# Kernel tuning notes

Measured on AMD Instinct MI355X. Metric: run time of the kernel, lower is better.

Reference implementation:

```python
"""One inference step (DEPTH layers) of a hybrid decoder with parallel head groups.

Each layer: adaLN-modulated sandwich-RMSNorm token-mixing sub-layer whose mixing width
(D_MODEL) is split into two parallel head groups fed by ONE combined input projection:
  * mLSTM matrix memory (4 heads x 128), exponential input gate, sigmoid forget gate,
    running-max stabiliser, chunkwise-parallel form with exact per-token causality;
  * multi-scale causal pooling mixer (4 channel groups x 128, trailing windows 2/4/8/16,
    cumulative-sum form, mean minus token, per-group linear map, per-channel scale);
concatenated into ONE output projection; then an adaLN-modulated sandwich-RMSNorm
squared-ReLU MLP (hidden 4*D_MODEL).

Inputs:
  x_prompt (BATCH, SEQ, D_MODEL), x_sample (DEC_BATCH, DEC_SEQ, D_MODEL)
  c_prompt (BATCH, D_MODEL), c_sample (DEC_BATCH, D_MODEL)
  state_C (DEPTH, DEC_BATCH, H, HEAD_DIM, HEAD_DIM)  stabilised mLSTM matrix memory (k x v)
  state_n (DEPTH, DEC_BATCH, H, HEAD_DIM)            stabilised mLSTM normaliser
  state_m (DEPTH, DEC_BATCH, H)                      running-max stabiliser
  state_pool (DEPTH, DEC_BATCH, 15, POOL_WIDTH)      last 15 pooling-input rows
  weights (leading DEPTH axis).
Output tuple:
  (y_prompt (BATCH,SEQ,D_MODEL), y_sample (DEC_BATCH,DEC_SEQ,D_MODEL),
   C_prompt (DEPTH,BATCH,H,HD,HD), n_prompt (DEPTH,BATCH,H,HD), m_prompt (DEPTH,BATCH,H),
   pool_prompt (DEPTH,BATCH,15,POOL_WIDTH),
   C_sample (DEPTH,DEC_BATCH,H,HD,HD), n_sample (DEPTH,DEC_BATCH,H,HD), m_sample (DEPTH,DEC_BATCH,H),
   pool_sample (DEPTH,DEC_BATCH,15,POOL_WIDTH))
"""
import jax, jax.numpy as jnp
from jax import lax

D_MODEL = 1024
BATCH = 8
SEQ = 2048
DEPTH = 1
DEC_BATCH = 128
DEC_SEQ = 1
PAST_LEN = 16384

MIX_WIDTH = D_MODEL
MLSTM_WIDTH = MIX_WIDTH // 2
POOL_WIDTH = MIX_WIDTH - MLSTM_WIDTH
N_HEADS = 4
HEAD_DIM = MLSTM_WIDTH // N_HEADS
POOL_WINDOWS = (2, 4, 8, 16)
N_POOL_GROUPS = len(POOL_WINDOWS)
POOL_GROUP_DIM = POOL_WIDTH // N_POOL_GROUPS
POOL_BUF = max(POOL_WINDOWS) - 1
D_FF = 4 * D_MODEL
CHUNK = 64
EPS = 1e-6
IN_COLS = 4 * MLSTM_WIDTH + 2 * N_HEADS + POOL_WIDTH


def _rmsnorm(x, g):
    xf = x.astype(jnp.float32)
    y = xf * lax.rsqrt(jnp.mean(xf * xf, axis=-1, keepdims=True) + EPS)
    return y * g.astype(jnp.float32)


def _mlstm_chunk(carry, xs):
    C0, n0, m0 = carry
    q, k, v, logf, ig = xs
    L = q.shape[2]
    b = jnp.cumsum(logf, axis=-1)
    causal = jnp.tril(jnp.ones((L, L), dtype=bool))
    dmat = b[..., :, None] - b[..., None, :] + ig[..., None, :]
    dmat = jnp.where(causal, dmat, -jnp.inf)
    g = b + m0[..., None]
    m = jnp.maximum(g, jnp.max(dmat, axis=-1))
    w = jnp.exp(dmat - m[..., None])
    a = jnp.exp(g - m)
    s = jnp.einsum('bhtd,bhsd->bhts', q, k) * w
    num = a[..., None] * jnp.einsum('bhtd,bhde->bhte', q, C0) + jnp.einsum('bhts,bhse->bhte', s, v)
    den = a * jnp.einsum('bhtd,bhd->bht', q, n0) + jnp.sum(s, axis=-1)
    h = num / jnp.maximum(jnp.abs(den), jnp.exp(-m))[..., None]
    mL = m[..., -1]
    aL = jnp.exp(g[..., -1] - mL)
    wL = jnp.exp(b[..., -1:] - b + ig - mL[..., None])
    C1 = aL[..., None, None] * C0 + jnp.einsum('bhs,bhsd,bhse->bhde', wL, k, v)
    n1 = aL[..., None] * n0 + jnp.einsum('bhs,bhsd->bhd', wL, k)
    return (C1, n1, mL), h


def _mlstm_sequence(q, k, v, logf, ig, C0, n0, m0):
    B, H, L, Dh = q.shape
    lc = CHUNK if L % CHUNK == 0 else L
    nc = L // lc

    def to_chunks(t):
        t = t.reshape(t.shape[:2] + (nc, lc) + t.shape[3:])
        return jnp.moveaxis(t, 2, 0)

    xs = (to_chunks(q), to_chunks(k), to_chunks(v), to_chunks(logf), to_chunks(ig))
    (C1, n1, m1), h = lax.scan(_mlstm_chunk, (C0, n0, m0), xs)
    h = jnp.moveaxis(h, 0, 2).reshape(B, H, L, Dh)
    return h, C1, n1, m1


def _pool_mixer(u, buf, pos0, w_pool, pool_scale):
    B, L, P = u.shape
    ext = jnp.concatenate([buf.astype(jnp.float32), u], axis=1)
    cs = jnp.cumsum(ext, axis=1)
    cs = jnp.pad(cs, ((0, 0), (1, 0), (0, 0)))
    pos = (pos0 + jnp.arange(L)).astype(jnp.float32)
    means = []
    for gi, win in enumerate(POOL_WINDOWS):
        sl = slice(gi * POOL_GROUP_DIM, (gi + 1) * POOL_GROUP_DIM)
        end = cs[:, POOL_BUF + 1:, sl]
        start = cs[:, POOL_BUF + 1 - win:POOL_BUF + 1 - win + L, sl]
        cnt = jnp.minimum(pos + 1.0, float(win))[None, :, None]
        means.append((end - start) / cnt)
    pooled = jnp.concatenate(means, axis=-1) - u
    pooled = pooled.reshape(B, L, N_POOL_GROUPS, POOL_GROUP_DIM)
    out = jnp.einsum('blgc,gcd->blgd', pooled, w_pool.astype(jnp.float32)).reshape(B, L, P)
    return out * pool_scale.astype(jnp.float32), ext[:, -POOL_BUF:]


def _layer(x, c, C0, n0, m0, buf, pos0, w_ada, b_ada, g_pre1, g_post1, w_in, b_ig, b_fg,
           g_head, w_pool, pool_scale, w_out, g_pre2, g_post2, w_up, w_down):
    dt = x.dtype
    B, L, _ = x.shape
    f32 = jnp.float32
    mod = jnp.einsum('bd,de->be', jax.nn.silu(c.astype(f32)), w_ada.astype(f32)) + b_ada.astype(f32)
    sh1, sc1, ga1, sh2, sc2, ga2 = jnp.split(mod[:, None, :], 6, axis=-1)

    hn = (_rmsnorm(x, g_pre1) * (1.0 + sc1) + sh1).astype(dt)
    z = jnp.einsum('bld,de->ble', hn, w_in).astype(f32)
    Wm = MLSTM_WIDTH
    q, k, v, o = z[..., :Wm], z[..., Wm:2 * Wm], z[..., 2 * Wm:3 * Wm], z[..., 3 * Wm:4 * Wm]
    ig = z[..., 4 * Wm:4 * Wm + N_HEADS] + b_ig.astype(f32)
    fg = z[..., 4 * Wm + N_HEADS:4 * Wm + 2 * N_HEADS] + b_fg.astype(f32)
    u = z[..., 4 * Wm + 2 * N_HEADS:]

    def heads(t):
        return t.reshape(B, L, N_HEADS, HEAD_DIM).transpose(0, 2, 1, 3)

    qh, kh, vh = heads(q), heads(k) * (HEAD_DIM ** -0.5), heads(v)
    logf = jax.nn.log_sigmoid(fg).transpose(0, 2, 1)
    igh = ig.transpose(0, 2, 1)
    h, C1, n1, m1 = _mlstm_sequence(qh, kh, vh, logf, igh, C0.astype(f32), n0.astype(f32), m0.astype(f32))
    h = h.transpose(0, 2, 1, 3)
    h = _rmsnorm(h, g_head) * jax.nn.sigmoid(heads(o).transpose(0, 2, 1, 3))
    h = h.reshape(B, L, Wm)

    p_out, buf1 = _pool_mixer(u, buf, pos0, w_pool, pool_scale)
    mix = jnp.concatenate([h, p_out], axis=-1).astype(dt)
    mix = jnp.einsum('blm,md->bld', mix, w_out)
    x = (x.astype(f32) + ga1 * _rmsnorm(mix, g_post1)).astype(dt)

    hn2 = (_rmsnorm(x, g_pre2) * (1.0 + sc2) + sh2).astype(dt)
    f = jnp.square(jax.nn.relu(jnp.einsum('bld,df->blf', hn2, w_up)))
    f = jnp.einsum('blf,fd->bld', f, w_down)
    x = (x.astype(f32) + ga2 * _rmsnorm(f, g_post2)).astype(dt)
    return x, C1, n1, m1, buf1


def setup_inputs(seed: int = 0) -> dict:
    key = jax.random.key(seed)
    ks = jax.random.split(key, 24)
    nrm = jax.random.normal
    f32 = jnp.float32
    d = {}
    d['x_prompt'] = nrm(ks[0], (BATCH, SEQ, D_MODEL), f32)
    d['x_sample'] = nrm(ks[1], (DEC_BATCH, DEC_SEQ, D_MODEL), f32)
    d['c_prompt'] = nrm(ks[2], (BATCH, D_MODEL), f32)
    d['c_sample'] = nrm(ks[3], (DEC_BATCH, D_MODEL), f32)
    d['state_C'] = nrm(ks[4], (DEPTH, DEC_BATCH, N_HEADS, HEAD_DIM, HEAD_DIM), f32) * HEAD_DIM ** -0.5
    d['state_n'] = nrm(ks[5], (DEPTH, DEC_BATCH, N_HEADS, HEAD_DIM), f32) * 0.5
    d['state_m'] = nrm(ks[6], (DEPTH, DEC_BATCH, N_HEADS), f32)
    d['state_pool'] = nrm(ks[7], (DEPTH, DEC_BATCH, POOL_BUF, POOL_WIDTH), f32)
    d['w_ada'] = nrm(ks[8], (DEPTH, D_MODEL, 6 * D_MODEL), f32) * D_MODEL ** -0.5
    d['b_ada'] = nrm(ks[9], (DEPTH, 6 * D_MODEL), f32) * 0.02
    d['g_pre1'] = 1.0 + 0.05 * nrm(ks[10], (DEPTH, D_MODEL), f32)
    d['g_post1'] = 1.0 + 0.05 * nrm(ks[11], (DEPTH, D_MODEL), f32)
    d['w_in'] = nrm(ks[12], (DEPTH, D_MODEL, IN_COLS), f32) * D_MODEL ** -0.5
    d['b_ig'] = 0.1 * nrm(ks[13], (DEPTH, N_HEADS), f32)
    d['b_fg'] = jnp.linspace(3.0, 6.0, N_HEADS, dtype=f32)[None, :] + 0.1 * nrm(ks[14], (DEPTH, N_HEADS), f32)
    d['g_head'] = 1.0 + 0.05 * nrm(ks[15], (DEPTH, HEAD_DIM), f32)
    d['w_pool'] = nrm(ks[16], (DEPTH, N_POOL_GROUPS, POOL_GROUP_DIM, POOL_GROUP_DIM), f32) * POOL_GROUP_DIM ** -0.5
    d['pool_scale'] = 0.5 + 0.1 * nrm(ks[17], (DEPTH, POOL_WIDTH), f32)
    d['w_out'] = nrm(ks[18], (DEPTH, MIX_WIDTH, D_MODEL), f32) * MIX_WIDTH ** -0.5
    d['g_pre2'] = 1.0 + 0.05 * nrm(ks[19], (DEPTH, D_MODEL), f32)
    d['g_post2'] = 1.0 + 0.05 * nrm(ks[20], (DEPTH, D_MODEL), f32)
    d['w_up'] = nrm(ks[21], (DEPTH, D_MODEL, D_FF), f32) * D_MODEL ** -0.5
    d['w_down'] = nrm(ks[22], (DEPTH, D_FF, D_MODEL), f32) * D_FF ** -0.5
    return d


def reference(x_prompt, x_sample, c_prompt, c_sample, state_C, state_n, state_m, state_pool,
              w_ada, b_ada, g_pre1, g_post1, w_in, b_ig, b_fg, g_head, w_pool, pool_scale,
              w_out, g_pre2, g_post2, w_up, w_down):
    f32 = jnp.float32
    xp, xs = x_prompt, x_sample
    Cp_l, np_l, mp_l, pp_l = [], [], [], []
    Cs_l, ns_l, ms_l, ps_l = [], [], [], []
    for l in range(DEPTH):
        w = (w_ada[l], b_ada[l], g_pre1[l], g_post1[l], w_in[l], b_ig[l], b_fg[l], g_head[l],
             w_pool[l], pool_scale[l], w_out[l], g_pre2[l], g_post2[l], w_up[l], w_down[l])
        C0 = jnp.zeros((BATCH, N_HEADS, HEAD_DIM, HEAD_DIM), f32)
        n0 = jnp.zeros((BATCH, N_HEADS, HEAD_DIM), f32)
        m0 = jnp.zeros((BATCH, N_HEADS), f32)
        b0 = jnp.zeros((BATCH, POOL_BUF, POOL_WIDTH), f32)
        xp, Cp, npv, mp, pp = _layer(xp, c_prompt, C0, n0, m0, b0, 0, *w)
        xs, Cs, nsv, ms, ps = _layer(xs, c_sample, state_C[l], state_n[l], state_m[l], state_pool[l], PAST_LEN, *w)
        Cp_l.append(Cp.astype(x_prompt.dtype)); np_l.append(npv.astype(x_prompt.dtype))
        mp_l.append(mp.astype(x_prompt.dtype)); pp_l.append(pp.astype(x_prompt.dtype))
        Cs_l.append(Cs.astype(state_C.dtype)); ns_l.append(nsv.astype(state_n.dtype))
        ms_l.append(ms.astype(state_m.dtype)); ps_l.append(ps.astype(state_pool.dtype))
    return (xp, xs,
            jnp.stack(Cp_l), jnp.stack(np_l), jnp.stack(mp_l), jnp.stack(pp_l),
            jnp.stack(Cs_l), jnp.stack(ns_l), jnp.stack(ms_l), jnp.stack(ps_l))
```

## Files before the change

### kernel.hip

```cpp
#include <hip/hip_runtime.h>
#include <hip/hip_cooperative_groups.h>
#include <cstdio>
#include <cstdint>
namespace cg = cooperative_groups;
namespace pg8 {
#define PG8_LAS __attribute__((address_space(3)))
typedef unsigned short bf16_t;
typedef short bf16x8 __attribute__((ext_vector_type(8)));
typedef float f32x4 __attribute__((ext_vector_type(4)));
typedef unsigned u32x4 __attribute__((ext_vector_type(4)));
constexpr int BM = 256, BK = 64, HALF = 128, HTB = HALF * BK * 2  , STAGE_BYTES = 8 * HTB, NXCD = 8, WGM = 8;

__host__ __device__ __forceinline__ int lds_byte(int r, int c) { const int st = (r >> 4) * 2 + (c >> 5), rr = r & 15, cc = c & 31, ob = rr * 64 + cc * 2; return st * 1024 + (ob ^ (((ob >> 9) & 1) << 5)); }
__host__ __device__ __forceinline__ void stage_rc(int b, int& R, int& C) { const int st = b / 1024, sb = b % 1024, swz = sb ^ (((sb >> 9) & 1) << 5); R = (st >> 1) * 16 + swz / 64; C = (st & 1) * 32 + (swz % 64) / 2; }
__host__ __device__ __forceinline__ int perm32(int rho) { const int n = rho >> 4, i = rho & 15; return 8 * (i >> 2) + 4 * n + (i & 3); }

struct Unit { int pm, pn; };
struct Gemm { const bf16_t* A; const bf16_t* Bt; int M, N, K; };

struct StaticOrder {
    int nM, nN, nwg, G, c;
    __host__ __device__ void init(int M, int N, int G_, int c_) { nM = M / BM; nN = N / BM; nwg = nM * nN; G = G_; c = c_; }
    __host__ __device__ bool next(int i, Unit& u) const {
        const long L = (long)i * G + c; if (L >= nwg) return false;
        int wgid = (int)L; { const int q = nwg / NXCD, r = nwg % NXCD, xcd = wgid % NXCD, off = wgid / NXCD; wgid = (xcd < r ? xcd * (q + 1) : r * (q + 1) + (xcd - r) * q) + off; }
        const int nig = WGM * nN, gid = wgid / nig, fm = gid * WGM, gsz = (nM - fm) < WGM ? (nM - fm) : WGM;
        u.pm = fm + ((wgid % nig) % gsz); u.pn = (wgid % nig) / gsz; return true;
    }
    __device__ __forceinline__ void a_ready(const Unit&) const {}
    __device__ __forceinline__ void done(const Unit&) const {}
};

__device__ __forceinline__ unsigned cvt_pk_bf16(float lo, float hi) { unsigned r; asm volatile("v_cvt_pk_bf16_f32 %0, %1, %2" : "=v"(r) : "v"(lo), "v"(hi)); return r; }
template <int ACT  > struct EpiB16 {
    static constexpr bool PERM = true, AFTER_DRAIN = false;
    bf16_t* O; int ldc;
    __device__ __forceinline__ void operator()(const f32x4 (&acc)[2][2][4][2], const Unit& u, int wr, int wc, int fr, int fq) const {
        const int row0 = u.pm * BM + wr * 64 + fr; const int col0 = u.pn * BM + wc * 32 + 8 * fq;
#pragma unroll
        for (int ai = 0; ai < 2; ++ai)
#pragma unroll
            for (int m = 0; m < 4; ++m) { bf16_t* rowp = O + (size_t)(row0 + ai * HALF + m * 16) * ldc + col0;
#pragma unroll
                for (int bj = 0; bj < 2; ++bj) { f32x4 v0 = acc[ai][bj][m][0], v1 = acc[ai][bj][m][1];
                    if (ACT == 1) {
#pragma unroll
                        for (int i = 0; i < 4; ++i) { float a = fmaxf(v0[i], 0.f), b = fmaxf(v1[i], 0.f); v0[i] = a * a; v1[i] = b * b; } }
                    u32x4 w; w.x = cvt_pk_bf16(v0[0], v0[1]); w.y = cvt_pk_bf16(v0[2], v0[3]); w.z = cvt_pk_bf16(v1[0], v1[1]); w.w = cvt_pk_bf16(v1[2], v1[3]);
                    *(u32x4*)(rowp + bj * HALF) = w; } }
    }
};
struct EpiF32 {
    static constexpr bool PERM = false, AFTER_DRAIN = false;
    float* O; int ldc;
    __device__ __forceinline__ void operator()(const f32x4 (&acc)[2][2][4][2], const Unit& u, int wr, int wc, int fr, int fq) const {
#pragma unroll
        for (int ai = 0; ai < 2; ++ai)
#pragma unroll
            for (int m = 0; m < 4; ++m) { float* rowp = O + (size_t)(u.pm * BM + ai * HALF + wr * 64 + m * 16 + fr) * ldc + u.pn * BM + wc * 32 + 4 * fq;
#pragma unroll
                for (int bj = 0; bj < 2; ++bj)
#pragma unroll
                    for (int n = 0; n < 2; ++n) *(f32x4*)(rowp + bj * HALF + n * 16) = acc[ai][bj][m][n]; }
    }
};
struct EpiB16CM {
    static constexpr bool PERM = true, AFTER_DRAIN = false;
    bf16_t* O; int R;
    __device__ __forceinline__ void operator()(const f32x4 (&acc)[2][2][4][2], const Unit& u, int wr, int wc, int fr, int fq) const {
        const int row0 = u.pm * BM + wr * 64 + fr; const int col0 = u.pn * BM + wc * 32 + 8 * fq;
#pragma unroll
        for (int bj = 0; bj < 2; ++bj) { bf16_t* pl = O + ((size_t)((col0 + bj * HALF) >> 3) * R + row0) * 8;
#pragma unroll
            for (int ai = 0; ai < 2; ++ai)
#pragma unroll
                for (int m = 0; m < 4; ++m) { const f32x4 v0 = acc[ai][bj][m][0], v1 = acc[ai][bj][m][1];
                    u32x4 w; w.x = cvt_pk_bf16(v0[0], v0[1]); w.y = cvt_pk_bf16(v0[2], v0[3]); w.z = cvt_pk_bf16(v1[0], v1[1]); w.w = cvt_pk_bf16(v1[2], v1[3]);
                    *(u32x4*)(pl + (size_t)(ai * HALF + m * 16) * 8) = w; } }
    }
};
template <class Epi, class Sched, bool ALIGN_EPI = false, bool SP2 = false>
__device__ __forceinline__ void gemm_phase(PG8_LAS unsigned char* lds, const Gemm g, const Sched& S, const Epi& E) {
    const int tid = threadIdx.x, wid = __builtin_amdgcn_readfirstlane(tid >> 6), lane = tid & 63, wr = wid >> 2, wc = wid & 3, fr = lane & 15, fq = lane >> 4;
    const int K = g.K, nt = K / BK;
    unsigned voffA[2], voffB[2];
#pragma unroll
    for (int i = 0; i < 2; ++i) { int R, C; stage_rc(tid * 16 + i * 8192, R, C); const int Rb = Epi::PERM ? ((R & ~31) + perm32(R & 31)) : R;
        voffA[i] = (unsigned)(R * K + C) * 2u; voffB[i] = (unsigned)(Rb * K + C) * 2u; }
    const size_t kstep = (size_t)(BK * 2);
    const size_t hstep = (size_t)HALF * K * 2;
    const size_t tstep = 2 * hstep;
    const unsigned ldsw = (unsigned)wid * 1024u;
    const int aoff = lds_byte(wr * 64 + fr, fq * 8), boff = lds_byte(wc * 32 + fr, fq * 8);
#define PG8_SA(b, h) (((b) * 2 + (h)) * HTB)
#define PG8_SB(b, h) ((4 + (b) * 2 + (h)) * HTB)
#define PG8_STAGE(bufoff, gbase, voff) do { _Pragma("unroll") for (int _i = 0; _i < 2; ++_i) \
        __builtin_amdgcn_global_load_lds((const unsigned*)((const char*)(gbase) + (voff)[_i]), (PG8_LAS unsigned*)(lds + (bufoff) + ldsw + _i * 8192), 16, 0, 0); } while (0)
#define PG8_LDA(dst, b, h) do { _Pragma("unroll") for (int m = 0; m < 4; ++m) _Pragma("unroll") for (int k = 0; k < 2; ++k) dst[m][k] = *(const PG8_LAS bf16x8*)(lds + PG8_SA(b, h) + aoff + m * 2048 + k * 1024); } while (0)
#define PG8_LDB(dst, b, h) do { _Pragma("unroll") for (int n = 0; n < 2; ++n) _Pragma("unroll") for (int k = 0; k < 2; ++k) dst[n][k] = *(const PG8_LAS bf16x8*)(lds + PG8_SB(b, h) + boff + n * 2048 + k * 1024); } while (0)
#define PG8_MMA(ai, bj, At, Bt) do { __builtin_amdgcn_s_setprio(1); _Pragma("unroll") for (int m = 0; m < 4; ++m) _Pragma("unroll") for (int n = 0; n < 2; ++n) _Pragma("unroll") for (int k = 0; k < 2; ++k) \
        acc[ai][bj][m][n] = __builtin_amdgcn_mfma_f32_16x16x32_bf16(Bt[n][k], At[m][k], acc[ai][bj][m][n], 0, 0, 0); __builtin_amdgcn_s_setprio(0); } while (0)
#define PG8_WAIT_V(n) asm volatile("s_waitcnt vmcnt(" #n ")" ::: "memory")
#define PG8_WAIT_L(n) asm volatile("s_waitcnt lgkmcnt(" #n ")" ::: "memory")
#define PG8_BAR __builtin_amdgcn_s_barrier()
#define PG8_SCHED __builtin_amdgcn_sched_barrier(0)
    Unit cur, nxt; int ui = 0;
    if (!S.next(0, cur)) return;
    f32x4 acc[2][2][4][2];
#pragma unroll
    for (int a = 0; a < 2; ++a)
#pragma unroll
        for (int b = 0; b < 2; ++b)
#pragma unroll
            for (int m = 0; m < 4; ++m)
#pragma unroll
                for (int n = 0; n < 2; ++n) acc[a][b][m][n] = (f32x4){0.f, 0.f, 0.f, 0.f};
    bf16x8 At[4][2], B0[2][2], B1[2][2];
    const char* cA = (const char*)g.A + (size_t)cur.pm * tstep; const char* cB = (const char*)g.Bt + (size_t)cur.pn * tstep;
    S.a_ready(cur);
    if constexpr (SP2) {
        PG8_STAGE(PG8_SB(0, 0), cB, voffB); PG8_STAGE(PG8_SB(0, 1), cB + hstep, voffB); PG8_STAGE(PG8_SA(0, 0), cA, voffA); PG8_STAGE(PG8_SA(0, 1), cA + hstep, voffA);
        if (wr == 1) PG8_BAR;
        PG8_WAIT_V(2); PG8_BAR;
        PG8_STAGE(PG8_SB(1, 0), cB + kstep, voffB); PG8_STAGE(PG8_SA(1, 0), cA + kstep, voffA); PG8_STAGE(PG8_SB(1, 1), cB + hstep + kstep, voffB);
        PG8_WAIT_V(6); PG8_BAR;
    } else {
        PG8_STAGE(PG8_SB(0, 0), cB, voffB); PG8_STAGE(PG8_SA(0, 0), cA, voffA); PG8_STAGE(PG8_SB(0, 1), cB + hstep, voffB); PG8_STAGE(PG8_SA(0, 1), cA + hstep, voffA);
        if (wr == 1) PG8_BAR;
        PG8_WAIT_V(4); PG8_BAR;
        PG8_STAGE(PG8_SB(1, 0), cB + kstep, voffB); PG8_STAGE(PG8_SA(1, 0), cA + kstep, voffA); PG8_STAGE(PG8_SB(1, 1), cB + hstep + kstep, voffB);
        PG8_WAIT_V(6); PG8_BAR;
    }
    for (;;) {
        const bool has_next = S.next(ui + 1, nxt);
        const char* nA = has_next ? (const char*)g.A + (size_t)nxt.pm * tstep : cA; const char* nB = has_next ? (const char*)g.Bt + (size_t)nxt.pn * tstep : cB;
        for (int t = 0; t < nt; t += 2) {
            const bool last = (t == nt - 2);
            const char* a1 = cA + (size_t)(t + 1) * kstep;
            const char* a2 = last ? nA : cA + (size_t)(t + 2) * kstep; const char* b2 = last ? nB : cB + (size_t)(t + 2) * kstep;
            const char* a3 = a2 + kstep; const char* b3 = b2 + kstep;
            if (last && has_next) S.a_ready(nxt);
            if constexpr (SP2) {
            PG8_LDB(B0, 0, 0); PG8_LDB(B1, 0, 1); PG8_SCHED; PG8_LDA(At, 0, 0); PG8_STAGE(PG8_SA(1, 1), a1 + hstep, voffA);
            PG8_WAIT_V(8); PG8_WAIT_L(0); PG8_BAR; PG8_MMA(0, 0, At, B0); PG8_MMA(0, 1, At, B1); PG8_BAR; PG8_SCHED;
            PG8_LDA(At, 0, 1); PG8_STAGE(PG8_SB(0, 0), b2, voffB); PG8_STAGE(PG8_SB(0, 1), b2 + hstep, voffB); PG8_STAGE(PG8_SA(0, 0), a2, voffA);
            PG8_WAIT_V(8); PG8_WAIT_L(0); PG8_BAR; PG8_MMA(1, 0, At, B0); PG8_MMA(1, 1, At, B1); PG8_BAR; PG8_SCHED;
            PG8_LDB(B0, 1, 0); PG8_LDB(B1, 1, 1); PG8_SCHED; PG8_LDA(At, 1, 0); PG8_STAGE(PG8_SA(0, 1), a2 + hstep, voffA);
            PG8_WAIT_V(8); PG8_WAIT_L(0); PG8_BAR; PG8_MMA(0, 0, At, B0); PG8_MMA(0, 1, At, B1); PG8_BAR; PG8_SCHED;
            PG8_LDA(At, 1, 1); PG8_STAGE(PG8_SB(1, 0), b3, voffB); PG8_STAGE(PG8_SB(1, 1), b3 + hstep, voffB); PG8_STAGE(PG8_SA(1, 0), a3, voffA);
            PG8_WAIT_V(8); PG8_WAIT_L(0); PG8_BAR; PG8_MMA(1, 0, At, B0); PG8_MMA(1, 1, At, B1); PG8_BAR; PG8_SCHED;
            } else {
            PG8_LDB(B0, 0, 0); PG8_SCHED; PG8_LDA(At, 0, 0); PG8_STAGE(PG8_SA(1, 1), a1 + hstep, voffA);
            PG8_WAIT_L(8); PG8_BAR; PG8_WAIT_L(0); PG8_MMA(0, 0, At, B0); PG8_BAR; PG8_SCHED;
            PG8_LDB(B1, 0, 1); PG8_STAGE(PG8_SB(0, 0), b2, voffB);
            PG8_BAR; PG8_WAIT_L(0); PG8_MMA(0, 1, At, B1); PG8_BAR;
            PG8_LDA(At, 0, 1); PG8_STAGE(PG8_SA(0, 0), a2, voffA);
            PG8_BAR; PG8_WAIT_L(0); PG8_MMA(1, 0, At, B0); PG8_BAR; PG8_SCHED;
            PG8_STAGE(PG8_SB(0, 1), b2 + hstep, voffB);
            PG8_WAIT_V(6); PG8_BAR; PG8_MMA(1, 1, At, B1); PG8_BAR;
            PG8_LDB(B0, 1, 0); PG8_SCHED; PG8_LDA(At, 1, 0); PG8_STAGE(PG8_SA(0, 1), a2 + hstep, voffA);
            PG8_WAIT_L(8); PG8_BAR; PG8_WAIT_L(0); PG8_MMA(0, 0, At, B0); PG8_BAR; PG8_SCHED;
            PG8_LDB(B1, 1, 1); PG8_STAGE(PG8_SB(1, 0), b3, voffB);
            PG8_BAR; PG8_WAIT_L(0); PG8_MMA(0, 1, At, B1); PG8_BAR;
            PG8_LDA(At, 1, 1); PG8_STAGE(PG8_SA(1, 0), a3, voffA);
            PG8_BAR; PG8_WAIT_L(0); PG8_MMA(1, 0, At, B0); PG8_BAR; PG8_SCHED;
            PG8_STAGE(PG8_SB(1, 1), b3 + hstep, voffB);
            PG8_WAIT_V(6); PG8_BAR; PG8_MMA(1, 1, At, B1); PG8_BAR;
            }
        }
        if constexpr (ALIGN_EPI) { if (wr == 0) PG8_BAR; }
        if constexpr (!Epi::AFTER_DRAIN) { E(acc, cur, wr, wc, fr, fq); S.done(cur); }
        if (!has_next) break;
#pragma unroll
        for (int a = 0; a < 2; ++a)
#pragma unroll
            for (int b = 0; b < 2; ++b)
#pragma unroll
                for (int m = 0; m < 4; ++m)
#pragma unroll
                    for (int n = 0; n < 2; ++n) acc[a][b][m][n] = (f32x4){0.f, 0.f, 0.f, 0.f};
        cur = nxt; cA = nA; cB = nB; ++ui;
        if constexpr (ALIGN_EPI) { if (wr == 1) PG8_BAR; }
    }
    PG8_WAIT_V(0);
    if constexpr (!ALIGN_EPI) { if (wr == 0) PG8_BAR; }
    PG8_BAR;
    if constexpr (Epi::AFTER_DRAIN) { E.fused(acc, cur, wr, wc, fr, fq, lds, wid, lane); S.done(cur); }
#undef PG8_SA
#undef PG8_SB
#undef PG8_STAGE
#undef PG8_LDA
#undef PG8_LDB
#undef PG8_MMA
#undef PG8_WAIT_V
#undef PG8_WAIT_L
#undef PG8_BAR
#undef PG8_SCHED
}
}

constexpr int D = 1024, MP = 16384, MS = 128, MT = MP + MS, SEQ = 2048, NBATCH = 8, FF = 4096;
constexpr int NZ = 2048;
constexpr int ZR = 16400;
constexpr int ZTR = 1040;
__device__ __forceinline__ size_t zc(int row, int col) { return ((size_t)(col >> 3) * ZR + row) * 8 + (col & 7); }
__device__ __forceinline__ size_t ztc(int wrow, int tok) { return ((size_t)(tok >> 3) * ZTR + wrow) * 8 + (tok & 7); }
constexpr int NZS = 2560;
constexpr int INC = 2568;
constexpr int NMOD = 136, NMODP = 144, MODC = 6144;
constexpr int NCH = 32;
constexpr int NITEM = 1024;
constexpr float EPS = 1e-6f;
constexpr float KSCALE = 0.08838834764831845f;

constexpr size_t MiB = 1u << 20;
constexpr size_t WS_WIN = 2 * MiB, WS_WOUT = 8 * MiB, WS_WUP = 10 * MiB, WS_WDN = 18 * MiB, WS_WADA = 26 * MiB, WS_WPOOL = 38 * MiB;
constexpr size_t WS_SILU = 38 * MiB + 256 * 1024, WS_MOD = 39 * MiB, WS_GATES = 43 * MiB;
constexpr size_t WS_CHB = 44 * MiB, WS_CHM = WS_CHB + 4096, WS_MST = WS_CHM + 4096, WS_NU = 44 * MiB + 256 * 1024, WS_NST = 44 * MiB + 768 * 1024, WS_ZS = 45 * MiB + 512 * 1024;
constexpr size_t WS_H = 47 * MiB;
constexpr size_t WS_Z = 80 * MiB;
constexpr size_t WS_ZT = 146 * MiB;
constexpr size_t WS_U = 179 * MiB;
constexpr size_t WS_CST = 211 * MiB;
constexpr size_t WS_T1 = 80 * MiB;
constexpr size_t WS_F = 80 * MiB;
constexpr size_t WS_T2 = 210 * MiB;
static_assert(WS_ZS + (size_t)MS * NZS * 2 <= WS_H && WS_H + (size_t)MT * D * 2 <= WS_Z && WS_Z + (size_t)(NZ / 8) * ZR * 16 <= WS_ZT && WS_ZT + (size_t)(MP / 8) * ZTR * 16 <= WS_U && WS_U + 32 * MiB <= WS_CST && WS_CST + 32 * MiB <= 256 * MiB, "ws map");
static_assert(WS_F + (size_t)MT * FF * 2 <= WS_T2 && WS_T2 + (size_t)MT * D * 2 <= 256 * MiB && WS_T1 + (size_t)MT * D * 4 <= WS_U, "ws map 2");

constexpr size_t O_YP = 0, O_YS = 16777216, O_CP = 16908288, O_NP = 17432576, O_MP = 17436672, O_PP = 17436704, O_CS = 17498144, O_NS = 25886752, O_MS = 25952288, O_PS = 25952800, O_END = 26935840;

constexpr int LDS_BYTES = 147456;
constexpr int CW_BAR = 4096;
constexpr size_t CTL_ZERO_BYTES = 65536;
constexpr int NWAVES = 8;

typedef unsigned short bf16;
typedef unsigned u32x4 __attribute__((ext_vector_type(4)));
typedef unsigned u32x2 __attribute__((ext_vector_type(2)));
typedef float f32x4 __attribute__((ext_vector_type(4)));
typedef short bf16x8 __attribute__((ext_vector_type(8)));

struct Args {
    const float *x_prompt, *x_sample, *c_prompt, *c_sample, *state_C, *state_n, *state_m, *state_pool, *w_ada, *b_ada, *g_pre1, *g_post1, *w_in, *b_ig, *b_fg, *g_head, *w_pool,
        *pool_scale, *w_out, *g_pre2, *g_post2, *w_up, *w_down;
    float* out; unsigned char* ws;
    int ph_lo, ph_hi;
};

__device__ __forceinline__ unsigned f2bf(float f) { unsigned u = __builtin_bit_cast(unsigned, f); return (u + 0x7fffu + ((u >> 16) & 1u)) >> 16; }
typedef float f32x2_t __attribute__((ext_vector_type(2)));
typedef __bf16 bf16x2_t __attribute__((ext_vector_type(2)));
__device__ __forceinline__ unsigned pk2(float lo, float hi) { f32x2_t v = {lo, hi}; bf16x2_t b = __builtin_convertvector(v, bf16x2_t); return __builtin_bit_cast(unsigned, b); }
__device__ __forceinline__ float bf2f(unsigned h) { return __builtin_bit_cast(float, h << 16); }
__device__ __forceinline__ float bflo(unsigned w) { return __builtin_bit_cast(float, w << 16); }
__device__ __forceinline__ float bfhi(unsigned w) { return __builtin_bit_cast(float, w & 0xffff0000u); }
__device__ __forceinline__ float wave_sum(float v) {
#pragma unroll
    for (int o = 1; o < 64; o <<= 1) v += __shfl_xor(v, o);
    return v;
}
__device__ __forceinline__ float wave_max(float v) {
#pragma unroll
    for (int o = 1; o < 64; o <<= 1) v = fmaxf(v, __shfl_xor(v, o));
    return v;
}
__device__ __forceinline__ float sigmoidf_(float x) { return 1.f / (1.f + __expf(-x)); }
__device__ __forceinline__ int mod_row(int row) { return row < MP ? (row >> 11) : (NBATCH + row - MP); }
__device__ __forceinline__ f32x4 mfma16(bf16x8 a, bf16x8 b, f32x4 c) { return __builtin_amdgcn_mfma_f32_16x16x32_bf16(a, b, c, 0, 0, 0); }

__device__ __forceinline__ void transpose_item(const float* W, int ldw, int nblk, int K, bf16* WT, float* scr, int item, int lane, float scale) {
    const int kb = item / nblk, nb = item % nblk, k0 = 64 * kb, n0 = 32 * nb;
#pragma unroll 8
    for (int i = 0; i < 32; ++i) { const int kk = 2 * i + (lane >> 5); scr[kk * 33 + (lane & 31)] = W[(size_t)(k0 + kk) * ldw + n0 + (lane & 31)] * scale; }
    asm volatile("s_waitcnt lgkmcnt(0)" ::: "memory");
    const int c = lane & 7;
#pragma unroll
    for (int j = 0; j < 4; ++j) { const int n = (lane >> 3) + 8 * j; const float* s = scr + (8 * c) * 33 + n;
        u32x4 o; o.x = pk2(s[0 * 33], s[1 * 33]); o.y = pk2(s[2 * 33], s[3 * 33]); o.z = pk2(s[4 * 33], s[5 * 33]); o.w = pk2(s[6 * 33], s[7 * 33]);
        *(u32x4*)(WT + (size_t)(n0 + n) * K + k0 + 8 * c) = o; }
    asm volatile("s_waitcnt lgkmcnt(0)" ::: "memory");
}

__device__ __forceinline__ void phase0(const Args& a, unsigned char* lds, int gw, int NGW, int lane, int wave) {
    float* scr = (float*)(lds + wave * 16384);
    unsigned char* ws = a.ws;
    constexpr int I_IN = 6 * 256, I_OUT = 16 * 32, I_UP = 16 * 128, I_DN = 64 * 32, I_ADA = 16 * 192, I_POOL = 32;
    constexpr int NIT = I_IN + I_OUT + I_UP + I_DN + I_ADA + I_POOL;
    for (int it = gw; it < NIT; it += NGW) {
        int r = it;
        if (r < I_IN) { const int blk = r >> 8, rr = r & 255;
            const int src = blk == 0 ? 0 : blk == 1 ? 512 : blk == 2 ? 512 : blk == 3 ? 1024 : blk == 4 ? 1536 : 2056;
            const int dst = blk == 0 ? 0 : blk == 1 ? 512 : blk == 2 ? 2048 : blk == 3 ? 2560 : blk == 4 ? 1024 : 1536;
            transpose_item(a.w_in + src, INC, 16, D, (bf16*)(ws + WS_WIN) + (size_t)dst * D, scr, rr, lane, (blk == 1 || blk == 2) ? KSCALE : 1.f); continue; } r -= I_IN;
        if (r < I_OUT) { transpose_item(a.w_out, D, 32, D, (bf16*)(ws + WS_WOUT), scr, r, lane, 1.f); continue; } r -= I_OUT;
        if (r < I_UP) { transpose_item(a.w_up, FF, 128, D, (bf16*)(ws + WS_WUP), scr, r, lane, 1.f); continue; } r -= I_UP;
        if (r < I_DN) { transpose_item(a.w_down, D, 32, FF, (bf16*)(ws + WS_WDN), scr, r, lane, 1.f); continue; } r -= I_DN;
        if (r < I_ADA) { transpose_item(a.w_ada, MODC, 192, D, (bf16*)(ws + WS_WADA), scr, r, lane, 1.f); continue; } r -= I_ADA;
        { const int g = r >> 3; transpose_item(a.w_pool + g * 16384, 128, 4, 128, (bf16*)(ws + WS_WPOOL) + g * 16384, scr, r & 7, lane, 1.f); }
    }
    bf16* S = (bf16*)(ws + WS_SILU);
    for (int i = gw * 64 + lane; i < NMODP * D; i += NGW * 64) {
        const int row = i >> 10, col = i & 1023; float v = 0.f;
        if (row < NBATCH) v = a.c_prompt[row * D + col]; else if (row < NMOD) v = a.c_sample[(row - NBATCH) * D + col];
        S[i] = (bf16)f2bf(v * sigmoidf_(v));
    }
}

template <int MODE> __device__ __forceinline__ void small_gemm(const bf16* A, const bf16* Bt, int N, int K, int Mtiles, int gw, int NGW, int lane, void* outp, const float* bias) {
    const int fr = lane & 15, fq = lane >> 4;
    const int ntile = Mtiles * (N >> 4);
    for (int tile = gw; tile < ntile; tile += NGW) {
        const int mt = tile % Mtiles, nt = tile / Mtiles;
        const bf16* ap = A + (size_t)(mt * 16 + fr) * K + fq * 8;
        const int brow = (MODE == 1 && nt >= 128) ? (nt + 32) * 16 : nt * 16;
        const bf16* bp = Bt + (size_t)(brow + fr) * K + fq * 8;
        f32x4 acc = (f32x4){0.f, 0.f, 0.f, 0.f};
#pragma unroll 8
        for (int k = 0; k < K; k += 32) { const bf16x8 av = *(const bf16x8*)(ap + k); const bf16x8 bv = *(const bf16x8*)(bp + k); acc = mfma16(av, bv, acc); }
        const int col = nt * 16 + fr;
#pragma unroll
        for (int j = 0; j < 4; ++j) { const int row = mt * 16 + fq * 4 + j; const float v = acc[j];
            if (MODE == 0) { if (row < NMOD) ((float*)outp)[(size_t)row * MODC + col] = v + bias[col]; }
            else if (MODE == 1) ((bf16*)outp)[(size_t)row * NZS + col] = (bf16)f2bf(v);
            else if (MODE == 2) ((float*)outp)[(size_t)row * D + col] = v;
            else if (MODE == 3) { const float r = fmaxf(v, 0.f); ((bf16*)outp)[(size_t)row * FF + col] = (bf16)f2bf(r * r); }
            else ((bf16*)outp)[(size_t)row * D + col] = (bf16)f2bf(v); }
    }
}

__device__ __forceinline__ void phase1a(const Args& a, unsigned char* lds, int gw, int NGW, int lane, int tid) {
    f32x4* wg4 = (f32x4*)lds;
    for (int i = tid; i < 2048; i += 512) { const int k = i >> 1, hf = i & 1; wg4[i] = *(const f32x4*)(a.w_in + (size_t)k * INC + 2048 + hf * 4); }
    __syncthreads();
    const float* MOD = (const float*)(a.ws + WS_MOD); bf16* HN = (bf16*)(a.ws + WS_H); float* GATES = (float*)(a.ws + WS_GATES);
    for (int row = gw; row < MT; row += NGW) {
        const float* xr = row < MP ? a.x_prompt + (size_t)row * D : a.x_sample + (size_t)(row - MP) * D;
        const float* md = MOD + (size_t)mod_row(row) * MODC;
        f32x4 v[4]; float ss = 0.f;
#pragma unroll
        for (int j = 0; j < 4; ++j) { v[j] = *(const f32x4*)(xr + j * 256 + lane * 4); ss += (v[j][0] * v[j][0] + v[j][1] * v[j][1]) + (v[j][2] * v[j][2] + v[j][3] * v[j][3]); }
        const float rstd = rsqrtf(wave_sum(ss) * (1.f / D) + EPS);
        float g0 = 0.f, g1 = 0.f, g2 = 0.f, g3 = 0.f, g4 = 0.f, g5 = 0.f, g6 = 0.f, g7 = 0.f;
#pragma unroll
        for (int j = 0; j < 4; ++j) { const int col = j * 256 + lane * 4;
            const f32x4 gp = *(const f32x4*)(a.g_pre1 + col), sh = *(const f32x4*)(md + col), sc = *(const f32x4*)(md + D + col);
            f32x4 h = v[j] * rstd * gp * (sc + 1.f) + sh;
            u32x2 o; o.x = pk2(h[0], h[1]); o.y = pk2(h[2], h[3]); *(u32x2*)(HN + (size_t)row * D + col) = o;
#pragma unroll
            for (int i = 0; i < 4; ++i) { const f32x4 w0 = wg4[(col + i) * 2], w1 = wg4[(col + i) * 2 + 1]; const float hv = h[i];
                g0 += hv * w0[0]; g1 += hv * w0[1]; g2 += hv * w0[2]; g3 += hv * w0[3]; g4 += hv * w1[0]; g5 += hv * w1[1]; g6 += hv * w1[2]; g7 += hv * w1[3]; } }
        g0 = wave_sum(g0); g1 = wave_sum(g1); g2 = wave_sum(g2); g3 = wave_sum(g3); g4 = wave_sum(g4); g5 = wave_sum(g5); g6 = wave_sum(g6); g7 = wave_sum(g7);
        if (lane == 0) {
            f32x4 ig = (f32x4){g0 + a.b_ig[0], g1 + a.b_ig[1], g2 + a.b_ig[2], g3 + a.b_ig[3]};
            f32x4 fg = (f32x4){g4 + a.b_fg[0], g5 + a.b_fg[1], g6 + a.b_fg[2], g7 + a.b_fg[3]}; f32x4 lf;
#pragma unroll
            for (int i = 0; i < 4; ++i) lf[i] = fminf(fg[i], 0.f) - log1pf(expf(-fabsf(fg[i])));
            *(f32x4*)(GATES + (size_t)row * 8) = ig; *(f32x4*)(GATES + (size_t)row * 8 + 4) = lf;
        }
    }
    __syncthreads();
}

__device__ __forceinline__ float scan_add(float v, int lane) {
#pragma unroll
    for (int o = 1; o < 64; o <<= 1) { const float t = __shfl_up(v, o); if (lane >= o) v += t; }
    return v;
}
__device__ __forceinline__ float scan_max(float v, int lane) {
#pragma unroll
    for (int o = 1; o < 64; o <<= 1) { const float t = __shfl_up(v, o); if (lane >= o) v = fmaxf(v, t); }
    return v;
}
__device__ __forceinline__ bf16x8 as_bf16x8(u32x4 v) { return __builtin_bit_cast(bf16x8, v); }

__device__ __forceinline__ void p2_chunk_job(const Args& a, int job, int lane_) {
    int lane = lane_; asm volatile("" : "+v"(lane));
    const int it = job >> 2, ep = job & 3, bh = it >> 5, c = it & 31, b = bh >> 2, h = bh & 3, r0 = b * SEQ + c * 64;
    const int fr = lane & 15, fq = lane >> 4;
    const float* GATES = (const float*)(a.ws + WS_GATES); const bf16* ZT = (const bf16*)(a.ws + WS_ZT);
    const float lf = GATES[(size_t)(r0 + lane) * 8 + 4 + h], ig = GATES[(size_t)(r0 + lane) * 8 + h];
    u32x4 raw[2][2]; bf16x8 ka[8][2];
#pragma unroll
    for (int ei = 0; ei < 2; ++ei)
#pragma unroll
        for (int ks = 0; ks < 2; ++ks) raw[ei][ks] = *(const u32x4*)(ZT + ztc(512 + h * 128 + (ep * 2 + ei) * 16 + fr, r0 + ks * 32 + fq * 8));
#pragma unroll
    for (int dt = 0; dt < 8; ++dt) { ka[dt][0] = *(const bf16x8*)(ZT + ztc(h * 128 + dt * 16 + fr, r0 + fq * 8)); ka[dt][1] = *(const bf16x8*)(ZT + ztc(h * 128 + dt * 16 + fr, r0 + 32 + fq * 8)); }
    __builtin_amdgcn_sched_barrier(0);
    const float bs = scan_add(lf, lane); const float B = __shfl(bs, 63); const float val = B - bs + ig; const float mloc = wave_max(val); const float wL = __expf(val - mloc);
    if (ep == 0 && lane == 0) { ((float*)(a.ws + WS_CHB))[it] = B; ((float*)(a.ws + WS_CHM))[it] = mloc; }
    float wv[2][8];
#pragma unroll
    for (int ks = 0; ks < 2; ++ks)
#pragma unroll
        for (int jj = 0; jj < 8; ++jj) wv[ks][jj] = __shfl(wL, ks * 32 + fq * 8 + jj);
    bf16x8 vb[2][2], wf[2];
#pragma unroll
    for (int ks = 0; ks < 2; ++ks) { u32x4 w; w.x = pk2(wv[ks][0], wv[ks][1]); w.y = pk2(wv[ks][2], wv[ks][3]); w.z = pk2(wv[ks][4], wv[ks][5]); w.w = pk2(wv[ks][6], wv[ks][7]); wf[ks] = as_bf16x8(w);
#pragma unroll
        for (int ei = 0; ei < 2; ++ei) { u32x4 o;
#pragma unroll
            for (int q = 0; q < 4; ++q) o[q] = pk2(bflo(raw[ei][ks][q]) * wv[ks][2 * q], bfhi(raw[ei][ks][q]) * wv[ks][2 * q + 1]);
            vb[ei][ks] = as_bf16x8(o); } }
    bf16* U = (bf16*)(a.ws + WS_U) + (size_t)it * 16384;
#pragma unroll
    for (int dt = 0; dt < 8; ++dt) {
        const bf16x8 a0 = ka[dt][0], a1 = ka[dt][1];
#pragma unroll
        for (int ei = 0; ei < 2; ++ei) { f32x4 acc = mfma16(a0, vb[ei][0], (f32x4){0.f, 0.f, 0.f, 0.f}); acc = mfma16(a1, vb[ei][1], acc);
            u32x2 o; o.x = pk2(acc[0], acc[1]); o.y = pk2(acc[2], acc[3]);
            *(u32x2*)(U + ((dt * 2 + (fq >> 1)) * 128 + (ep * 2 + ei) * 16 + fr) * 8 + (fq & 1) * 4) = o; }
        if ((dt >> 1) == ep) { f32x4 accn = mfma16(a0, wf[0], (f32x4){0.f, 0.f, 0.f, 0.f}); accn = mfma16(a1, wf[1], accn);
            if (fr == 0) *(f32x4*)((float*)(a.ws + WS_NU) + (size_t)it * 128 + dt * 16 + fq * 4) = accn; }
    }
}

#define POOL_WLOAD() bf16x8 wa[8]; do { _Pragma("unroll") for (int dt = 0; dt < 8; ++dt) wa[dt] = *(const bf16x8*)(WP + wofs + dt * 2048 + ks * 32); } while (0)
#define POOL_MMA_STEP() do { _Pragma("unroll") for (int dt = 0; dt < 8; ++dt) acc[dt] = mfma16(wa[dt], pfk, acc[dt]); } while (0)
#define POOL_STORE(mixrow) do { _Pragma("unroll") for (int dt = 0; dt < 8; ++dt) { const f32x4 sc = *(const f32x4*)(a.pool_scale + gi * 128 + dt * 16 + fq * 4); \
        u32x2 o; o.x = pk2(acc[dt][0] * sc[0], acc[dt][1] * sc[1]); o.y = pk2(acc[dt][2] * sc[2], acc[dt][3] * sc[3]); \
        *(u32x2*)((bf16*)(a.ws + WS_H) + (size_t)(mixrow) * D + 512 + gi * 128 + dt * 16 + fq * 4) = o; } } while (0)

template <int WIN> __device__ __forceinline__ void pool_prompt_body(const Args& a, int b, int t0, int gi, int lane_) {
    int lane = lane_; asm volatile("" : "+v"(lane));
    const int fr = lane & 15, fq = lane >> 4, t = t0 + fr;
    const bf16* Z = (const bf16*)(a.ws + WS_Z); const bf16* WP = (const bf16*)(a.ws + WS_WPOOL) + gi * 16384; const int wofs = fr * 128 + fq * 8;
    const float inv = 1.f / (float)min(t + 1, WIN);
    f32x4 acc[8];
#pragma unroll
    for (int dt = 0; dt < 8; ++dt) acc[dt] = (f32x4){0.f, 0.f, 0.f, 0.f};
#pragma unroll 1
    for (int ks = 0; ks < 4; ++ks) { const int c0 = ks * 32 + fq * 8;
        const bf16* ub = Z + zc(b * SEQ, 1536 + gi * 128 + c0);
        POOL_WLOAD();
        u32x4 w[WIN];
#pragma unroll
        for (int jj = 0; jj < WIN; ++jj) { const int tj = max(t - jj, 0); w[jj] = *(const u32x4*)(ub + (size_t)tj * 8); }
        __builtin_amdgcn_sched_barrier(0);
        const u32x4 u0 = w[0];
        float s0 = bflo(u0[0]), s1 = bfhi(u0[0]), s2 = bflo(u0[1]), s3 = bfhi(u0[1]), s4 = bflo(u0[2]), s5 = bfhi(u0[2]), s6 = bflo(u0[3]), s7 = bfhi(u0[3]);
#pragma unroll
        for (int jj = 1; jj < WIN; ++jj) { const float vld = (t - jj >= 0) ? 1.f : 0.f;
            s0 += bflo(w[jj][0]) * vld; s1 += bfhi(w[jj][0]) * vld; s2 += bflo(w[jj][1]) * vld; s3 += bfhi(w[jj][1]) * vld;
            s4 += bflo(w[jj][2]) * vld; s5 += bfhi(w[jj][2]) * vld; s6 += bflo(w[jj][3]) * vld; s7 += bfhi(w[jj][3]) * vld; }
        u32x4 o; o.x = pk2(s0 * inv - bflo(u0[0]), s1 * inv - bfhi(u0[0])); o.y = pk2(s2 * inv - bflo(u0[1]), s3 * inv - bfhi(u0[1]));
        o.z = pk2(s4 * inv - bflo(u0[2]), s5 * inv - bfhi(u0[2])); o.w = pk2(s6 * inv - bflo(u0[3]), s7 * inv - bfhi(u0[3]));
        const bf16x8 pfk = as_bf16x8(o);
        if (t0 == SEQ - 16 && fr >= 1) { float* pp = a.out + O_PP + (size_t)(b * 15 + fr - 1) * 512 + gi * 128 + c0;
            *(f32x4*)pp = (f32x4){bflo(u0[0]), bfhi(u0[0]), bflo(u0[1]), bfhi(u0[1])}; *(f32x4*)(pp + 4) = (f32x4){bflo(u0[2]), bfhi(u0[2]), bflo(u0[3]), bfhi(u0[3])}; }
        POOL_MMA_STEP();
    }
    POOL_STORE(b * SEQ + t);
}
__device__ __forceinline__ void p2_pool_prompt_job(const Args& a, int job, int lane) {
    const int r = job >> 11, q = job & 2047, gi = r ? 3 - (q & 3) : (q & 3), bt = (q >> 2) + r * 512, b = bt >> 7, t0 = (bt & 127) * 16;
    if (gi == 0) pool_prompt_body<2>(a, b, t0, 0, lane); else if (gi == 1) pool_prompt_body<4>(a, b, t0, 1, lane);
    else if (gi == 2) pool_prompt_body<8>(a, b, t0, 2, lane); else pool_prompt_body<16>(a, b, t0, 3, lane);
}

template <int WIN> __device__ __forceinline__ void pool_sample_body(const Args& a, int tile, int gi, int lane_) {
    int lane = lane_; asm volatile("" : "+v"(lane));
    const int fr = lane & 15, fq = lane >> 4, bsi = tile * 16 + fr;
    const bf16* ZS = (const bf16*)(a.ws + WS_ZS); const bf16* WP = (const bf16*)(a.ws + WS_WPOOL) + gi * 16384; const int wofs = fr * 128 + fq * 8;
    const float inv = 1.f / (float)WIN;
    f32x4 acc[8];
#pragma unroll
    for (int dt = 0; dt < 8; ++dt) acc[dt] = (f32x4){0.f, 0.f, 0.f, 0.f};
#pragma unroll 1
    for (int ks = 0; ks < 4; ++ks) { const int c0 = ks * 32 + fq * 8;
        POOL_WLOAD();
        const u32x4 u0 = *(const u32x4*)(ZS + (size_t)bsi * NZS + 1536 + gi * 128 + c0);
        f32x4 p0[WIN], p1[WIN];
#pragma unroll
        for (int jj = 1; jj < WIN; ++jj) { const float* sp = a.state_pool + (size_t)(bsi * 15 + 15 - jj) * 512 + gi * 128 + c0; p0[jj] = *(const f32x4*)sp; p1[jj] = *(const f32x4*)(sp + 4); }
        __builtin_amdgcn_sched_barrier(0);
        float s0 = bflo(u0[0]), s1 = bfhi(u0[0]), s2 = bflo(u0[1]), s3 = bfhi(u0[1]), s4 = bflo(u0[2]), s5 = bfhi(u0[2]), s6 = bflo(u0[3]), s7 = bfhi(u0[3]);
#pragma unroll
        for (int jj = 1; jj < WIN; ++jj) { s0 += p0[jj][0]; s1 += p0[jj][1]; s2 += p0[jj][2]; s3 += p0[jj][3]; s4 += p1[jj][0]; s5 += p1[jj][1]; s6 += p1[jj][2]; s7 += p1[jj][3]; }
        u32x4 o; o.x = pk2(s0 * inv - bflo(u0[0]), s1 * inv - bfhi(u0[0])); o.y = pk2(s2 * inv - bflo(u0[1]), s3 * inv - bfhi(u0[1]));
        o.z = pk2(s4 * inv - bflo(u0[2]), s5 * inv - bfhi(u0[2])); o.w = pk2(s6 * inv - bflo(u0[3]), s7 * inv - bfhi(u0[3]));
        const bf16x8 pfk = as_bf16x8(o);
        POOL_MMA_STEP();
    }
    POOL_STORE(MP + bsi);
}
__device__ __forceinline__ void p2_pool_sample_job(const Args& a, int job, int lane) {
    const int gi = job & 3, tile = job >> 2;
    if (gi == 0) pool_sample_body<2>(a, tile, 0, lane); else if (gi == 1) pool_sample_body<4>(a, tile, 1, lane);
    else if (gi == 2) pool_sample_body<8>(a, tile, 2, lane); else pool_sample_body<16>(a, tile, 3, lane);
}

__device__ __forceinline__ void p2_sample_item(const Args& a, unsigned char* lds, int it2, int tid, int lane, int wave) {
    const int bs = it2 >> 2, h = it2 & 3, r = MP + bs, sh = bs * 4 + h;
    const bf16* ZS = (const bf16*)(a.ws + WS_ZS) + (size_t)bs * NZS; const float* GATES = (const float*)(a.ws + WS_GATES); bf16* MIX = (bf16*)(a.ws + WS_H);
    float* qs = (float*)lds; float* ks = qs + 128; float* vs = qs + 256; float* scal = qs + 384; float* hs = qs + 512; float* red = qs + 1024;
    if (tid < 128) { qs[tid] = bf2f(ZS[h * 128 + tid]); ks[tid] = bf2f(ZS[512 + h * 128 + tid]); vs[tid] = bf2f(ZS[2048 + h * 128 + tid]); }
    __syncthreads();
    if (wave == 0) {
        const float n0a = a.state_n[(size_t)sh * 128 + lane], n0b = a.state_n[(size_t)sh * 128 + 64 + lane];
        const float qk = wave_sum(qs[lane] * ks[lane] + qs[lane + 64] * ks[lane + 64]);
        const float qn = wave_sum(qs[lane] * n0a + qs[lane + 64] * n0b);
        const float ig = GATES[(size_t)r * 8 + h], lf = GATES[(size_t)r * 8 + 4 + h], m0 = a.state_m[sh];
        const float g = lf + m0, m = fmaxf(g, ig), w = __expf(ig - m), al = __expf(g - m);
        const float s = qk * w, den = al * qn + s, dn = fmaxf(fabsf(den), __expf(-m));
        if (lane == 0) { scal[0] = al; scal[1] = w; scal[2] = s; scal[3] = dn; a.out[O_MS + sh] = m; }
        a.out[O_NS + (size_t)sh * 128 + lane] = al * n0a + w * ks[lane]; a.out[O_NS + (size_t)sh * 128 + 64 + lane] = al * n0b + w * ks[lane + 64];
    }
    __syncthreads();
    {
        const int e4 = (tid & 31) * 4, dg = tid >> 5; const float al = scal[0], w = scal[1];
        const f32x4 v4 = *(const f32x4*)(vs + e4); f32x4 part = (f32x4){0.f, 0.f, 0.f, 0.f};
        const float* C0 = a.state_C + (size_t)sh * 16384; float* C1 = a.out + O_CS + (size_t)sh * 16384;
        f32x4 c0[8];
#pragma unroll
        for (int dd = 0; dd < 8; ++dd) c0[dd] = *(const f32x4*)(C0 + (dg * 8 + dd) * 128 + e4);
#pragma unroll
        for (int dd = 0; dd < 8; ++dd) { const int d = dg * 8 + dd; part += c0[dd] * qs[d]; *(f32x4*)(C1 + d * 128 + e4) = c0[dd] * al + v4 * (w * ks[d]); }
        *(f32x4*)(red + dg * 128 + e4) = part;
    }
    __syncthreads();
    if (tid < 128) { float qc = 0.f;
#pragma unroll
        for (int dg = 0; dg < 16; ++dg) qc += red[dg * 128 + tid];
        hs[tid] = (scal[0] * qc + scal[2] * vs[tid]) / scal[3]; }
    __syncthreads();
    if (wave == 0) {
        const float h0 = hs[lane], h1 = hs[lane + 64];
        const float rstd = rsqrtf(wave_sum(h0 * h0 + h1 * h1) * (1.f / 128.f) + EPS);
        const float o0 = bf2f(ZS[1024 + h * 128 + lane]), o1 = bf2f(ZS[1024 + h * 128 + 64 + lane]);
        MIX[(size_t)r * D + h * 128 + lane] = (bf16)f2bf(h0 * rstd * a.g_head[lane] * sigmoidf_(o0));
        MIX[(size_t)r * D + h * 128 + 64 + lane] = (bf16)f2bf(h1 * rstd * a.g_head[lane + 64] * sigmoidf_(o1));
    }
    for (int idx = tid; idx < 15 * 128; idx += 512) { const int i = idx >> 7, cc = h * 128 + (idx & 127);
        a.out[O_PS + (size_t)(bs * 15 + i) * 512 + cc] = i < 14 ? a.state_pool[(size_t)(bs * 15 + i + 1) * 512 + cc] : bf2f(ZS[1536 + cc]); }
    __syncthreads();
}

#ifndef PROBE_P2SUB
#define PROBE_P2SUB 0
#endif
__device__ __forceinline__ void phase2(const Args& a, unsigned char* lds, int gw, int NGW, int tid, int lane, int wave) {
    for (int rp = 0; rp < 1 + ((PROBE_P2SUB & 1) ? 2 : 0); ++rp)
    for (int it = blockIdx.x; it < 512; it += gridDim.x) p2_sample_item(a, lds, it, tid, lane, wave);
    for (int rp = 0; rp < 1 + ((PROBE_P2SUB & 2) ? 2 : 0); ++rp)
    for (int job = gw; job < 4096; job += NGW) p2_chunk_job(a, job, lane);
    for (int rp = 0; rp < 1 + ((PROBE_P2SUB & 4) ? 2 : 0); ++rp)
    for (int job = gw; job < 4096 + 32; job += NGW) { if (job < 4096) p2_pool_prompt_job(a, job, lane); else p2_pool_sample_job(a, job - 4096, lane); }
}

__device__ __forceinline__ void phase3(const Args& a, int tid) {
    const bf16* U = (const bf16*)(a.ws + WS_U); bf16* CST = (bf16*)(a.ws + WS_CST);
    const float* CHB = (const float*)(a.ws + WS_CHB); const float* CHM = (const float*)(a.ws + WS_CHM); float* MST = (float*)(a.ws + WS_MST);
    const float* NU = (const float*)(a.ws + WS_NU); float* NST = (float*)(a.ws + WS_NST);
    for (int idx = blockIdx.x * 512 + tid; idx < 32 * 4096; idx += gridDim.x * 512) {
        const int bh = idx >> 12, rem = idx & 4095, e = (rem >> 1) & 127, d4 = (rem >> 8) * 8 + (rem & 1) * 4;
        f32x4 C = (f32x4){0.f, 0.f, 0.f, 0.f}; float m = 0.f, nacc = 0.f;
#pragma unroll 8
        for (int c = 0; c < NCH; ++c) { const int it = bh * 32 + c;
            const u32x2 uw = *(const u32x2*)(U + (size_t)it * 16384 + rem * 4); const f32x4 u = (f32x4){bflo(uw.x), bfhi(uw.x), bflo(uw.y), bfhi(uw.y)};
            u32x2 o; o.x = pk2(C[0], C[1]); o.y = pk2(C[2], C[3]); *(u32x2*)(CST + (size_t)it * 16384 + rem * 4) = o;
            float nu = 0.f;
            if (rem < 128) { NST[(size_t)it * 128 + rem] = nacc; nu = NU[(size_t)it * 128 + rem]; }
            if (rem == 0) MST[it] = m;
            const float B = CHB[it], ml = CHM[it], m2 = fmaxf(B + m, ml), al = __expf(B + m - m2), be = __expf(ml - m2);
            C = C * al + u * be; nacc = al * nacc + be * nu; m = m2; }
        float* CP = a.out + O_CP + (size_t)bh * 16384;
#pragma unroll
        for (int i = 0; i < 4; ++i) CP[(d4 + i) * 128 + e] = C[i];
        if (rem < 128) a.out[O_NP + (size_t)bh * 128 + rem] = nacc;
        if (rem == 0) a.out[O_MP + bh] = m;
    }
}

__device__ __forceinline__ void p4_job(const Args& a, int job, int lane_) {
    int lane = lane_; asm volatile("" : "+v"(lane));
    const int it = job >> 2, tt = job & 3, bh = it >> 5, c = it & 31, b = bh >> 2, h = bh & 3, r0 = b * SEQ + c * 64;
    const int fr = lane & 15, fq = lane >> 4, tl = tt * 16 + fr;
    const bf16* Z = (const bf16*)(a.ws + WS_Z); const float* GATES = (const float*)(a.ws + WS_GATES); bf16* MIX = (bf16*)(a.ws + WS_H);
    const bf16* CST = (const bf16*)(a.ws + WS_CST) + (size_t)it * 16384; const bf16* ZT = (const bf16*)(a.ws + WS_ZT);
    const float lf = GATES[(size_t)(r0 + lane) * 8 + 4 + h], ig = GATES[(size_t)(r0 + lane) * 8 + h];
    const float m0 = ((const float*)(a.ws + WS_MST))[it];
    bf16x8 qf[4], kf[4][4];
#pragma unroll
    for (int ks = 0; ks < 4; ++ks) qf[ks] = *(const bf16x8*)(Z + zc(r0 + tl, h * 128 + ks * 32 + fq * 8));
#pragma unroll
    for (int st = 0; st < 4; ++st)
#pragma unroll
        for (int ks = 0; ks < 4; ++ks) kf[st][ks] = *(const bf16x8*)(Z + zc(r0 + st * 16 + fr, 512 + h * 128 + ks * 32 + fq * 8));
    f32x4 n0v[4][2];
    { const float* n0 = (const float*)(a.ws + WS_NST) + (size_t)it * 128;
#pragma unroll
        for (int ks = 0; ks < 4; ++ks) { n0v[ks][0] = *(const f32x4*)(n0 + ks * 32 + fq * 8); n0v[ks][1] = *(const f32x4*)(n0 + ks * 32 + fq * 8 + 4); } }
    __builtin_amdgcn_sched_barrier(0);
    const float bs = scan_add(lf, lane); const float cs = ig - bs; const float pm = scan_max(cs, lane); const float mt = bs + fmaxf(m0, pm); const float at = __expf(bs + m0 - mt);
    const float bm_t = __shfl(bs - mt, tl), a_t = __shfl(at, tl), em_t = __expf(-__shfl(mt, tl));
    float sv[4][4]; float ssum = 0.f;
#pragma unroll
    for (int st = 0; st < 4; ++st) { f32x4 acc = (f32x4){0.f, 0.f, 0.f, 0.f};
#pragma unroll
        for (int ks = 0; ks < 4; ++ks) acc = mfma16(kf[st][ks], qf[ks], acc);
#pragma unroll
        for (int j = 0; j < 4; ++j) { const int s = st * 16 + fq * 4 + j; const float cj = __shfl(cs, s);
            const float w = (s <= tl) ? __expf(bm_t + cj) : 0.f; sv[st][j] = acc[j] * w; ssum += sv[st][j]; } }
    ssum += __shfl_xor(ssum, 16); ssum += __shfl_xor(ssum, 32);
    bf16x8 sf[2];
#pragma unroll
    for (int kp = 0; kp < 2; ++kp) { u32x4 w; w.x = pk2(sv[2 * kp][0], sv[2 * kp][1]); w.y = pk2(sv[2 * kp][2], sv[2 * kp][3]); w.z = pk2(sv[2 * kp + 1][0], sv[2 * kp + 1][1]); w.w = pk2(sv[2 * kp + 1][2], sv[2 * kp + 1][3]); sf[kp] = as_bf16x8(w); }
    f32x4 accn = (f32x4){0.f, 0.f, 0.f, 0.f};
#pragma unroll
    for (int ks = 0; ks < 4; ++ks) { const f32x4 x0 = n0v[ks][0], x1 = n0v[ks][1];
        u32x4 w; w.x = pk2(x0[0], x0[1]); w.y = pk2(x0[2], x0[3]); w.z = pk2(x1[0], x1[1]); w.w = pk2(x1[2], x1[3]); accn = mfma16(as_bf16x8(w), qf[ks], accn); }
    const float inv = 1.f / fmaxf(fabsf(a_t * accn[0] + ssum), em_t);
    f32x4 hT[8]; float ss = 0.f;
    bf16x8 cb[4][4]; u32x2 vlo[4][2], vhi[4][2];
#define P4_LOAD(buf, et) do { _Pragma("unroll") for (int ks = 0; ks < 4; ++ks) cb[buf][ks] = *(const bf16x8*)(CST + ((ks * 4 + fq) * 128 + (et) * 16 + fr) * 8); \
        _Pragma("unroll") for (int kp = 0; kp < 2; ++kp) { const bf16* vp = ZT + ztc(512 + h * 128 + (et) * 16 + fr, r0 + kp * 32 + fq * 4); vlo[buf][kp] = *(const u32x2*)vp; vhi[buf][kp] = *(const u32x2*)(vp + (size_t)2 * ZTR * 8); } } while (0)
#pragma unroll
    for (int eg = 0; eg < 2; ++eg) {
#pragma unroll
        for (int i = 0; i < 4; ++i) P4_LOAD(i, eg * 4 + i);
        __builtin_amdgcn_sched_barrier(0);
#pragma unroll
        for (int i = 0; i < 4; ++i) { const int et = eg * 4 + i;
            f32x4 acc1 = (f32x4){0.f, 0.f, 0.f, 0.f}, acc2 = (f32x4){0.f, 0.f, 0.f, 0.f};
#pragma unroll
            for (int ks = 0; ks < 4; ++ks) acc1 = mfma16(cb[i][ks], qf[ks], acc1);
#pragma unroll
            for (int kp = 0; kp < 2; ++kp) { u32x4 w; w.x = vlo[i][kp].x; w.y = vlo[i][kp].y; w.z = vhi[i][kp].x; w.w = vhi[i][kp].y; acc2 = mfma16(as_bf16x8(w), sf[kp], acc2); }
#pragma unroll
            for (int j = 0; j < 4; ++j) { const float hv = (a_t * acc1[j] + acc2[j]) * inv; hT[et][j] = hv; ss += hv * hv; } }
        __builtin_amdgcn_sched_barrier(0);
    }
#undef P4_LOAD
    ss += __shfl_xor(ss, 16); ss += __shfl_xor(ss, 32);
    const float rstd = rsqrtf(ss * (1.f / 128.f) + EPS);
    bf16* mrow = MIX + (size_t)(r0 + tl) * D + h * 128;
    u32x2 ow[8];
#pragma unroll
    for (int et = 0; et < 8; ++et) ow[et] = *(const u32x2*)(Z + zc(r0 + tl, 1024 + h * 128 + et * 16 + fq * 4));
    __builtin_amdgcn_sched_barrier(0);
#pragma unroll
    for (int et = 0; et < 8; ++et) { const f32x4 gh = *(const f32x4*)(a.g_head + et * 16 + fq * 4);
        u32x2 o; o.x = pk2(hT[et][0] * rstd * gh[0] * sigmoidf_(bflo(ow[et].x)), hT[et][1] * rstd * gh[1] * sigmoidf_(bfhi(ow[et].x)));
        o.y = pk2(hT[et][2] * rstd * gh[2] * sigmoidf_(bflo(ow[et].y)), hT[et][3] * rstd * gh[3] * sigmoidf_(bfhi(ow[et].y)));
        *(u32x2*)(mrow + et * 16 + fq * 4) = o; }
}

__device__ __forceinline__ void phase6(const Args& a, int gw, int NGW, int lane) {
    const float* MOD = (const float*)(a.ws + WS_MOD); const float* T1 = (const float*)(a.ws + WS_T1); bf16* HN = (bf16*)(a.ws + WS_H);
    for (int row = gw; row < MT; row += NGW) {
        const float* xr = row < MP ? a.x_prompt + (size_t)row * D : a.x_sample + (size_t)(row - MP) * D;
        const float* md = MOD + (size_t)mod_row(row) * MODC; const float* tr = T1 + (size_t)row * D; float* orow = a.out + (size_t)row * D;
        f32x4 t[4], x1[4]; float ss = 0.f;
#pragma unroll
        for (int j = 0; j < 4; ++j) { t[j] = *(const f32x4*)(tr + j * 256 + lane * 4); ss += (t[j][0] * t[j][0] + t[j][1] * t[j][1]) + (t[j][2] * t[j][2] + t[j][3] * t[j][3]); }
        const float rstd = rsqrtf(wave_sum(ss) * (1.f / D) + EPS); float ss2 = 0.f;
#pragma unroll
        for (int j = 0; j < 4; ++j) { const int col = j * 256 + lane * 4;
            const f32x4 xv = *(const f32x4*)(xr + col), gp = *(const f32x4*)(a.g_post1 + col), ga = *(const f32x4*)(md + 2 * D + col);
            x1[j] = xv + ga * (t[j] * rstd * gp); *(f32x4*)(orow + col) = x1[j];
            ss2 += (x1[j][0] * x1[j][0] + x1[j][1] * x1[j][1]) + (x1[j][2] * x1[j][2] + x1[j][3] * x1[j][3]); }
        const float rstd2 = rsqrtf(wave_sum(ss2) * (1.f / D) + EPS);
#pragma unroll
        for (int j = 0; j < 4; ++j) { const int col = j * 256 + lane * 4;
            const f32x4 gp = *(const f32x4*)(a.g_pre2 + col), sh = *(const f32x4*)(md + 3 * D + col), sc = *(const f32x4*)(md + 4 * D + col);
            const f32x4 h = x1[j] * rstd2 * gp * (sc + 1.f) + sh;
            u32x2 o; o.x = pk2(h[0], h[1]); o.y = pk2(h[2], h[3]); *(u32x2*)(HN + (size_t)row * D + col) = o; }
    }
}

__device__ __forceinline__ void phase9(const Args& a, int gw, int NGW, int lane) {
    const float* MOD = (const float*)(a.ws + WS_MOD); const bf16* T2 = (const bf16*)(a.ws + WS_T2);
    for (int row = gw; row < MT; row += NGW) {
        const float* md = MOD + (size_t)mod_row(row) * MODC; const bf16* tr = T2 + (size_t)row * D; float* orow = a.out + (size_t)row * D;
        f32x4 t[4]; float ss = 0.f;
#pragma unroll
        for (int j = 0; j < 4; ++j) { const u32x2 w = *(const u32x2*)(tr + j * 256 + lane * 4); t[j] = (f32x4){bflo(w.x), bfhi(w.x), bflo(w.y), bfhi(w.y)};
            ss += (t[j][0] * t[j][0] + t[j][1] * t[j][1]) + (t[j][2] * t[j][2] + t[j][3] * t[j][3]); }
        const float rstd = rsqrtf(wave_sum(ss) * (1.f / D) + EPS);
#pragma unroll
        for (int j = 0; j < 4; ++j) { const int col = j * 256 + lane * 4;
            const f32x4 xv = *(const f32x4*)(orow + col), gp = *(const f32x4*)(a.g_post2 + col), ga = *(const f32x4*)(md + 5 * D + col);
            *(f32x4*)(orow + col) = xv + ga * (t[j] * rstd * gp); }
    }
}

#define LAS __attribute__((address_space(3)))
#define XB_TMO      128
#define XB_XCNT(j)  (256  + 64 * (j))
#define XB_XSUB(j)  (1280 + 64 * (j))
#define XB_XGEN(j)  (2304 + 64 * (j))
#define XB_TOP      3328
#define XB_TOPGEN   3392
#define XCD_BAR_WORDS 3456
#define XB_SPIN_CAP (1u << 18)

__device__ __forceinline__ unsigned xb_ld(unsigned* p)              { return __hip_atomic_load(p, __ATOMIC_RELAXED, __HIP_MEMORY_SCOPE_AGENT); }
__device__ __forceinline__ unsigned xb_add(unsigned* p, unsigned v) { return __hip_atomic_fetch_add(p, v, __ATOMIC_RELAXED, __HIP_MEMORY_SCOPE_AGENT); }
__device__ __forceinline__ unsigned xb_xcc_id() { return (unsigned)__builtin_amdgcn_s_getreg((3 << 11) | 20) & 0xFu; }
#define XB_SPIN(cond, bar) do { unsigned _sp = 0; while (cond) { __builtin_amdgcn_s_sleep(1); \
    if ((++_sp & 255u) == 0u) { if (xb_ld(&(bar)[XB_TMO])) break; if (_sp > XB_SPIN_CAP) { atomicAdd(&(bar)[XB_TMO], 1u); break; } } } } while (0)

struct XcdBarrier {
    unsigned* bar; unsigned x;
    volatile LAS unsigned* st;
};

__device__ __forceinline__ XcdBarrier xcd_barrier_post(unsigned* bar, volatile LAS unsigned* st) {
    XcdBarrier b; b.bar = bar; b.x = xb_xcc_id(); b.st = st;
    if (threadIdx.x == 0) (void)xb_add(&bar[XB_XCNT(b.x)], 1u);
    return b;
}
__device__ __forceinline__ void xcd_barrier_complete(unsigned* bar, unsigned x, unsigned& nloc, unsigned& nx) {
    const unsigned G = gridDim.x * gridDim.y * gridDim.z;
    unsigned sum, cnt, mine, sp = 0u;
    for (;;) {
        sum = 0u; cnt = 0u; mine = 0u;
#pragma unroll
        for (unsigned j = 0; j < 16; ++j) { const unsigned c = xb_ld(&bar[XB_XCNT(j)]); sum += c; cnt += (c > 0u) ? 1u : 0u; mine = (j == x) ? c : mine; }
        if (sum == G) break;
        __builtin_amdgcn_s_sleep(1);
        if ((++sp & 255u) == 0u) { if (xb_ld(&bar[XB_TMO])) break; if (sp > XB_SPIN_CAP) { atomicAdd(&bar[XB_TMO], 1u); break; } }
    }
    nloc = mine > 0u ? mine : 1u; nx = cnt > 0u ? cnt : 1u;
}

__device__ __forceinline__ void xcd_barrier(const XcdBarrier& b) {
    asm volatile("s_waitcnt vmcnt(0)" ::: "memory");
    __syncthreads();
    if (threadIdx.x == 0) {
        unsigned* bar = b.bar;
        __builtin_amdgcn_s_waitcnt(0);
        unsigned nloc = b.st[0], nx = b.st[1];
        if (nloc == 0u) { xcd_barrier_complete(bar, b.x, nloc, nx); b.st[0] = nloc; b.st[1] = nx; }
        const unsigned old = xb_add(&bar[XB_XSUB(b.x)], 1u);
        const unsigned gen = old / nloc;
        if (old + 1u == (gen + 1u) * nloc) {
            __builtin_amdgcn_fence(__ATOMIC_RELEASE, "agent");
            asm volatile("s_waitcnt vmcnt(0)" ::: "memory");
            const unsigned og = xb_add(&bar[XB_TOP], 1u);
            const unsigned tg = og / nx;
            if (og + 1u == (tg + 1u) * nx) xb_add(&bar[XB_TOPGEN], 1u);
            else XB_SPIN(xb_ld(&bar[XB_TOPGEN]) == tg, bar);
            __builtin_amdgcn_fence(__ATOMIC_ACQUIRE, "agent");
            xb_add(&bar[XB_XGEN(b.x)], 1u);
            asm volatile("s_waitcnt vmcnt(0)" ::: "memory");
        } else {
            XB_SPIN(xb_ld(&bar[XB_XGEN(b.x)]) == gen, bar);
            __builtin_amdgcn_fence(__ATOMIC_ACQUIRE, "agent");
            asm volatile("s_waitcnt vmcnt(0)" ::: "memory");
        }
    }
    __syncthreads();
}

__global__ void __launch_bounds__(NWAVES * 64, 2) mk_fwd(Args a) {
    extern __shared__ __attribute__((aligned(16))) unsigned char lds[];
    cg::grid_group grid = cg::this_grid();
    const int tid = threadIdx.x, lane = tid & 63, wave = __builtin_amdgcn_readfirstlane(tid >> 6);
    const int G = gridDim.x, gw = blockIdx.x * NWAVES + wave, NGW = G * NWAVES;
    const int gwr = (G - 1 - (int)blockIdx.x) * NWAVES + wave;
    PG8_LAS unsigned char* ldsl = (PG8_LAS unsigned char*)lds;
    unsigned char* ws = a.ws;
    const int lo = a.ph_lo, hi = a.ph_hi;
    if (lo > 1000) grid.sync();
    if (tid < 64) ((unsigned*)(lds + 131072))[tid] = 0u;
    __syncthreads();
    XcdBarrier bar = xcd_barrier_post((unsigned*)ws + CW_BAR, (volatile LAS unsigned*)(lds + 131072) + 8);
#define IN(k) (lo <= (k) && (k) < hi)
#define GSYNC() xcd_barrier(bar)
#define SEAM(k) do { if (IN(k) && IN((k) + 1)) GSYNC(); } while (0)
#ifndef PROBE_MASK
#define PROBE_MASK 0
#endif
#ifndef PROBE_SYNCS
#define PROBE_SYNCS 0
#endif
#define REPS(k) (((PROBE_MASK >> (k)) & 1) ? 2 : 0)
#define PRE(k) for (int rep_ = 0; rep_ < REPS(k); ++rep_)
    for (int i_ = 0; i_ < PROBE_SYNCS; ++i_) GSYNC();

    PRE(0) {
        if (IN(0)) phase0(a, lds, gw, NGW, lane, wave);
        GSYNC(); }
    if (IN(0)) phase0(a, lds, gw, NGW, lane, wave);
    SEAM(0);
    PRE(1) {
        if (IN(1)) small_gemm<0>((const bf16*)(ws + WS_SILU), (const bf16*)(ws + WS_WADA), MODC, D, NMODP / 16, gw, NGW, lane, ws + WS_MOD, a.b_ada);
        GSYNC(); }
    if (IN(1)) small_gemm<0>((const bf16*)(ws + WS_SILU), (const bf16*)(ws + WS_WADA), MODC, D, NMODP / 16, gw, NGW, lane, ws + WS_MOD, a.b_ada);
    SEAM(1);
    PRE(2) {
        if (IN(2)) phase1a(a, lds, gw, NGW, lane, tid);
        GSYNC(); }
    if (IN(2)) phase1a(a, lds, gw, NGW, lane, tid);
    SEAM(2);
    PRE(3) {
        if (IN(3)) {
            { pg8::Gemm g{(const bf16*)(ws + WS_H), (const bf16*)(ws + WS_WIN), MP, NZ, D}; pg8::StaticOrder S; S.init(MP, NZ, G, (int)blockIdx.x);
              pg8::EpiB16CM E{(bf16*)(ws + WS_Z), ZR};
              pg8::gemm_phase<pg8::EpiB16CM, pg8::StaticOrder, true, true>(ldsl, g, S, E); }
            { pg8::Gemm g{(const bf16*)(ws + WS_WIN) + (size_t)2048 * D, (const bf16*)(ws + WS_H), 1024, MP, D}; pg8::StaticOrder S; S.init(1024, MP, G, (int)blockIdx.x);
              pg8::EpiB16CM E{(bf16*)(ws + WS_ZT), ZTR};
              pg8::gemm_phase<pg8::EpiB16CM, pg8::StaticOrder, false, true>(ldsl, g, S, E); }
            small_gemm<1>((const bf16*)(ws + WS_H) + (size_t)MP * D, (const bf16*)(ws + WS_WIN), NZS, D, MS / 16, gw, NGW, lane, ws + WS_ZS, nullptr);
        }
        GSYNC(); }
    if (IN(3)) {
        { pg8::Gemm g{(const bf16*)(ws + WS_H), (const bf16*)(ws + WS_WIN), MP, NZ, D}; pg8::StaticOrder S; S.init(MP, NZ, G, (int)blockIdx.x);
          pg8::EpiB16CM E{(bf16*)(ws + WS_Z), ZR};
          pg8::gemm_phase<pg8::EpiB16CM, pg8::StaticOrder, true, true>(ldsl, g, S, E); }
        { pg8::Gemm g{(const bf16*)(ws + WS_WIN) + (size_t)2048 * D, (const bf16*)(ws + WS_H), 1024, MP, D}; pg8::StaticOrder S; S.init(1024, MP, G, (int)blockIdx.x);
          pg8::EpiB16CM E{(bf16*)(ws + WS_ZT), ZTR};
          pg8::gemm_phase<pg8::EpiB16CM, pg8::StaticOrder, false, true>(ldsl, g, S, E); }
        small_gemm<1>((const bf16*)(ws + WS_H) + (size_t)MP * D, (const bf16*)(ws + WS_WIN), NZS, D, MS / 16, gw, NGW, lane, ws + WS_ZS, nullptr);
    }
    SEAM(3);
    PRE(4) {
        if (IN(4)) phase2(a, lds, gw, NGW, tid, lane, wave);
        GSYNC(); }
    if (IN(4)) phase2(a, lds, gw, NGW, tid, lane, wave);
    SEAM(4);
    PRE(5) {
        if (IN(5)) phase3(a, tid);
        GSYNC(); }
    if (IN(5)) phase3(a, tid);
    SEAM(5);
    PRE(6) {
        if (IN(6)) { for (int job = gw; job < 4096; job += NGW) p4_job(a, job, lane); }
        GSYNC(); }
    if (IN(6)) { for (int job = gw; job < 4096; job += NGW) p4_job(a, job, lane); }
    SEAM(6);
    PRE(7) {
        if (IN(7)) {
            pg8::Gemm g{(const bf16*)(ws + WS_H), (const bf16*)(ws + WS_WOUT), MP, D, D}; pg8::StaticOrder S; S.init(MP, D, G, (int)blockIdx.x);
            pg8::EpiF32 E{(float*)(ws + WS_T1), D};
            pg8::gemm_phase<pg8::EpiF32, pg8::StaticOrder, false, true>(ldsl, g, S, E);
            small_gemm<2>((const bf16*)(ws + WS_H) + (size_t)MP * D, (const bf16*)(ws + WS_WOUT), D, D, MS / 16, gw, NGW, lane, (float*)(ws + WS_T1) + (size_t)MP * D, nullptr);
        }
        GSYNC(); }
    if (IN(7)) {
        pg8::Gemm g{(const bf16*)(ws + WS_H), (const bf16*)(ws + WS_WOUT), MP, D, D}; pg8::StaticOrder S; S.init(MP, D, G, (int)blockIdx.x);
        pg8::EpiF32 E{(float*)(ws + WS_T1), D};
        pg8::gemm_phase<pg8::EpiF32, pg8::StaticOrder, false, true>(ldsl, g, S, E);
        small_gemm<2>((const bf16*)(ws + WS_H) + (size_t)MP * D, (const bf16*)(ws + WS_WOUT), D, D, MS / 16, gw, NGW, lane, (float*)(ws + WS_T1) + (size_t)MP * D, nullptr);
    }
    SEAM(7);
    PRE(8) {
        if (IN(8)) phase6(a, gw, NGW, lane);
        GSYNC(); }
    if (IN(8)) phase6(a, gw, NGW, lane);
    SEAM(8);
    PRE(9) {
        if (IN(9)) {
            pg8::Gemm g{(const bf16*)(ws + WS_H), (const bf16*)(ws + WS_WUP), MP, FF, D}; pg8::StaticOrder S; S.init(MP, FF, G, (int)blockIdx.x);
            pg8::EpiB16<1> E{(bf16*)(ws + WS_F), FF};
            pg8::gemm_phase<pg8::EpiB16<1>, pg8::StaticOrder, true, true>(ldsl, g, S, E);
            small_gemm<3>((const bf16*)(ws + WS_H) + (size_t)MP * D, (const bf16*)(ws + WS_WUP), FF, D, MS / 16, gw, NGW, lane, (bf16*)(ws + WS_F) + (size_t)MP * FF, nullptr);
        }
        GSYNC(); }
    if (IN(9)) {
        pg8::Gemm g{(const bf16*)(ws + WS_H), (const bf16*)(ws + WS_WUP), MP, FF, D}; pg8::StaticOrder S; S.init(MP, FF, G, (int)blockIdx.x);
        pg8::EpiB16<1> E{(bf16*)(ws + WS_F), FF};
        pg8::gemm_phase<pg8::EpiB16<1>, pg8::StaticOrder, true, true>(ldsl, g, S, E);
        small_gemm<3>((const bf16*)(ws + WS_H) + (size_t)MP * D, (const bf16*)(ws + WS_WUP), FF, D, MS / 16, gw, NGW, lane, (bf16*)(ws + WS_F) + (size_t)MP * FF, nullptr);
    }
    SEAM(9);
    PRE(10) {
        if (IN(10)) {
            pg8::Gemm g{(const bf16*)(ws + WS_F), (const bf16*)(ws + WS_WDN), MP, D, FF}; pg8::StaticOrder S; S.init(MP, D, G, (int)blockIdx.x);
            pg8::EpiB16<0> E{(bf16*)(ws + WS_T2), D};
            pg8::gemm_phase<pg8::EpiB16<0>, pg8::StaticOrder, false, true>(ldsl, g, S, E);
            small_gemm<4>((const bf16*)(ws + WS_F) + (size_t)MP * FF, (const bf16*)(ws + WS_WDN), D, FF, MS / 16, gw, NGW, lane, (bf16*)(ws + WS_T2) + (size_t)MP * D, nullptr);
        }
        GSYNC(); }
    if (IN(10)) {
        pg8::Gemm g{(const bf16*)(ws + WS_F), (const bf16*)(ws + WS_WDN), MP, D, FF}; pg8::StaticOrder S; S.init(MP, D, G, (int)blockIdx.x);
        pg8::EpiB16<0> E{(bf16*)(ws + WS_T2), D};
        pg8::gemm_phase<pg8::EpiB16<0>, pg8::StaticOrder, false, true>(ldsl, g, S, E);
        small_gemm<4>((const bf16*)(ws + WS_F) + (size_t)MP * FF, (const bf16*)(ws + WS_WDN), D, FF, MS / 16, gw, NGW, lane, (bf16*)(ws + WS_T2) + (size_t)MP * D, nullptr);
    }
    SEAM(10);
    if (IN(11)) phase9(a, gw, NGW, lane);
#undef IN
#undef SEAM
}

#ifndef MK_SPLIT
#define MK_SPLIT 0
#endif
extern "C" void kernel_launch(void* const* d_in, const int* in_sizes, int n_in, void* d_out, int out_size, void* d_ws, size_t ws_size, hipStream_t stream) {
    static int grid = 0;
    if (grid == 0) {
        int dev = 0, cus = 0, per_cu = 0;
        if (hipGetDevice(&dev) != hipSuccess || hipDeviceGetAttribute(&cus, hipDeviceAttributeMultiprocessorCount, dev) != hipSuccess) { fprintf(stderr, "kernel_launch: device query failed\n"); grid = -1; return; }
        if (hipFuncSetAttribute((const void*)mk_fwd, hipFuncAttributeMaxDynamicSharedMemorySize, LDS_BYTES) != hipSuccess) { fprintf(stderr, "kernel_launch: hipFuncSetAttribute failed\n"); grid = -1; return; }
        if (hipOccupancyMaxActiveBlocksPerMultiprocessor(&per_cu, (const void*)mk_fwd, NWAVES * 64, LDS_BYTES) != hipSuccess || per_cu < 1) { fprintf(stderr, "kernel_launch: occupancy query says %d\n", per_cu); per_cu = 1; }
        (void)hipGetLastError();
        grid = cus;
        if (n_in != 23 || out_size != (int)O_END || ws_size < 256 * MiB) fprintf(stderr, "kernel_launch: unexpected sizes n_in %d out %d ws %zu\n", n_in, out_size, ws_size);
    }
    if (grid < 0) return;
    Args a{};
    const float** pp = (const float**)&a;
    for (int i = 0; i < 23; ++i) pp[i] = (const float*)d_in[i];
    a.out = (float*)d_out; a.ws = (unsigned char*)d_ws;
    if (hipMemsetAsync(d_ws, 0, CTL_ZERO_BYTES, stream) != hipSuccess) { fprintf(stderr, "kernel_launch: memset failed\n"); return; }
#if MK_SPLIT
    for (int p = 0; p < 12; ++p) { a.ph_lo = p; a.ph_hi = p + 1; hipLaunchKernelGGL(mk_fwd, dim3(grid), dim3(NWAVES * 64), LDS_BYTES, stream, a); }
#else
    a.ph_lo = 0; a.ph_hi = 12;
    void* args[] = {&a};
    hipError_t e = hipLaunchCooperativeKernel((const void*)mk_fwd, dim3(grid), dim3(NWAVES * 64), args, LDS_BYTES, stream);
    if (e != hipSuccess) fprintf(stderr, "cooperative launch failed: %s (grid %d)\n", hipGetErrorString(e), grid);
#endif
}
```

Measured before the change: 819.2 us.

## Use column-blocked operand layouts for decode-path small GEMMs and split-K down projection

Adds copies of the in/out/up/down weights and the decode activations in a column-blocked (k/8, row, 8) layout, so each MFMA fragment load in the small decode GEMMs reads 16 adjacent rows contiguously instead of striding by K. The down-projection small GEMM is replaced by a split-K version: four waves each cover a quarter of K and the partial sums are reduced through LDS. The workspace map is also reshuffled, with T2 aliased onto H and the C-state buffer onto U. This costs extra weight-transpose writes in phase 0, extra activation stores, and more workspace.

```diff
diff --git a/kernel.hip b/kernel.hip
--- a/kernel.hip
+++ b/kernel.hip
@@ -221,12 +221,14 @@
 constexpr size_t WS_Z = 80 * MiB;
 constexpr size_t WS_ZT = 146 * MiB;
 constexpr size_t WS_U = 179 * MiB;
-constexpr size_t WS_CST = 211 * MiB;
+constexpr size_t WS_CST = WS_U;
 constexpr size_t WS_T1 = 80 * MiB;
 constexpr size_t WS_F = 80 * MiB;
-constexpr size_t WS_T2 = 210 * MiB;
-static_assert(WS_ZS + (size_t)MS * NZS * 2 <= WS_H && WS_H + (size_t)MT * D * 2 <= WS_Z && WS_Z + (size_t)(NZ / 8) * ZR * 16 <= WS_ZT && WS_ZT + (size_t)(MP / 8) * ZTR * 16 <= WS_U && WS_U + 32 * MiB <= WS_CST && WS_CST + 32 * MiB <= 256 * MiB, "ws map");
-static_assert(WS_F + (size_t)MT * FF * 2 <= WS_T2 && WS_T2 + (size_t)MT * D * 2 <= 256 * MiB && WS_T1 + (size_t)MT * D * 4 <= WS_U, "ws map 2");
+constexpr size_t WS_T2 = WS_H;
+constexpr size_t WS_WINC = 211 * MiB, WS_WOUTC = 217 * MiB, WS_WUPC = 219 * MiB, WS_WDNC = 227 * MiB;
+constexpr size_t WS_HNS = 235 * MiB, WS_MIXS = WS_HNS + 256 * 1024, WS_FS = 236 * MiB;
+static_assert(WS_ZS + (size_t)MS * NZS * 2 <= WS_H && WS_H + (size_t)MT * D * 2 <= WS_Z && WS_Z + (size_t)(NZ / 8) * ZR * 16 <= WS_ZT && WS_ZT + (size_t)(MP / 8) * ZTR * 16 <= WS_U && WS_U + 32 * MiB <= 256 * MiB, "ws map");
+static_assert(WS_F + (size_t)MT * FF * 2 <= WS_WINC && WS_U + 32 * MiB <= WS_WINC && WS_T1 + (size_t)MT * D * 4 <= WS_U && WS_FS + MiB <= 256 * MiB, "ws map 2");
 
 constexpr size_t O_YP = 0, O_YS = 16777216, O_CP = 16908288, O_NP = 17432576, O_MP = 17436672, O_PP = 17436704, O_CS = 17498144, O_NS = 25886752, O_MS = 25952288, O_PS = 25952800, O_END = 26935840;
 
@@ -269,7 +271,7 @@
 __device__ __forceinline__ int mod_row(int row) { return row < MP ? (row >> 11) : (NBATCH + row - MP); }
 __device__ __forceinline__ f32x4 mfma16(bf16x8 a, bf16x8 b, f32x4 c) { return __builtin_amdgcn_mfma_f32_16x16x32_bf16(a, b, c, 0, 0, 0); }
 
-__device__ __forceinline__ void transpose_item(const float* W, int ldw, int nblk, int K, bf16* WT, float* scr, int item, int lane, float scale) {
+__device__ __forceinline__ void transpose_item(const float* W, int ldw, int nblk, int K, bf16* WT, float* scr, int item, int lane, float scale, int cmR = 0, bf16* WT2 = nullptr, int cmR2 = 0) {
     const int kb = item / nblk, nb = item % nblk, k0 = 64 * kb, n0 = 32 * nb;
 #pragma unroll 8
     for (int i = 0; i < 32; ++i) { const int kk = 2 * i + (lane >> 5); scr[kk * 33 + (lane & 31)] = W[(size_t)(k0 + kk) * ldw + n0 + (lane & 31)] * scale; }
@@ -278,7 +280,8 @@
 #pragma unroll
     for (int j = 0; j < 4; ++j) { const int n = (lane >> 3) + 8 * j; const float* s = scr + (8 * c) * 33 + n;
         u32x4 o; o.x = pk2(s[0 * 33], s[1 * 33]); o.y = pk2(s[2 * 33], s[3 * 33]); o.z = pk2(s[4 * 33], s[5 * 33]); o.w = pk2(s[6 * 33], s[7 * 33]);
-        *(u32x4*)(WT + (size_t)(n0 + n) * K + k0 + 8 * c) = o; }
+        if (cmR) *(u32x4*)(WT + ((size_t)((k0 >> 3) + c) * cmR + n0 + n) * 8) = o; else *(u32x4*)(WT + (size_t)(n0 + n) * K + k0 + 8 * c) = o;
+        if (WT2) *(u32x4*)(WT2 + ((size_t)((k0 >> 3) + c) * cmR2 + n0 + n) * 8) = o; }
     asm volatile("s_waitcnt lgkmcnt(0)" ::: "memory");
 }
 
@@ -292,40 +295,57 @@
         if (r < I_IN) { const int blk = r >> 8, rr = r & 255;
             const int src = blk == 0 ? 0 : blk == 1 ? 512 : blk == 2 ? 512 : blk == 3 ? 1024 : blk == 4 ? 1536 : 2056;
             const int dst = blk == 0 ? 0 : blk == 1 ? 512 : blk == 2 ? 2048 : blk == 3 ? 2560 : blk == 4 ? 1024 : 1536;
-            transpose_item(a.w_in + src, INC, 16, D, (bf16*)(ws + WS_WIN) + (size_t)dst * D, scr, rr, lane, (blk == 1 || blk == 2) ? KSCALE : 1.f); continue; } r -= I_IN;
-        if (r < I_OUT) { transpose_item(a.w_out, D, 32, D, (bf16*)(ws + WS_WOUT), scr, r, lane, 1.f); continue; } r -= I_OUT;
-        if (r < I_UP) { transpose_item(a.w_up, FF, 128, D, (bf16*)(ws + WS_WUP), scr, r, lane, 1.f); continue; } r -= I_UP;
-        if (r < I_DN) { transpose_item(a.w_down, D, 32, FF, (bf16*)(ws + WS_WDN), scr, r, lane, 1.f); continue; } r -= I_DN;
-        if (r < I_ADA) { transpose_item(a.w_ada, MODC, 192, D, (bf16*)(ws + WS_WADA), scr, r, lane, 1.f); continue; } r -= I_ADA;
-        { const int g = r >> 3; transpose_item(a.w_pool + g * 16384, 128, 4, 128, (bf16*)(ws + WS_WPOOL) + g * 16384, scr, r & 7, lane, 1.f); }
+            transpose_item(a.w_in + src, INC, 16, D, (bf16*)(ws + WS_WIN) + (size_t)dst * D, scr, rr, lane, (blk == 1 || blk == 2) ? KSCALE : 1.f, 0, (bf16*)(ws + WS_WINC) + (size_t)dst * 8, 3072); continue; } r -= I_IN;
+        if (r < I_OUT) { transpose_item(a.w_out, D, 32, D, (bf16*)(ws + WS_WOUT), scr, r, lane, 1.f, 0, (bf16*)(ws + WS_WOUTC), D); continue; } r -= I_OUT;
+        if (r < I_UP) { transpose_item(a.w_up, FF, 128, D, (bf16*)(ws + WS_WUP), scr, r, lane, 1.f, 0, (bf16*)(ws + WS_WUPC), FF); continue; } r -= I_UP;
+        if (r < I_DN) { transpose_item(a.w_down, D, 32, FF, (bf16*)(ws + WS_WDN), scr, r, lane, 1.f, 0, (bf16*)(ws + WS_WDNC), D); continue; } r -= I_DN;
+        if (r < I_ADA) { transpose_item(a.w_ada, MODC, 192, D, (bf16*)(ws + WS_WADA), scr, r, lane, 1.f, MODC); continue; } r -= I_ADA;
+        { const int g = r >> 3; transpose_item(a.w_pool + g * 16384, 128, 4, 128, (bf16*)(ws + WS_WPOOL) + g * 16384, scr, r & 7, lane, 1.f, 128); }
     }
     bf16* S = (bf16*)(ws + WS_SILU);
     for (int i = gw * 64 + lane; i < NMODP * D; i += NGW * 64) {
         const int row = i >> 10, col = i & 1023; float v = 0.f;
         if (row < NBATCH) v = a.c_prompt[row * D + col]; else if (row < NMOD) v = a.c_sample[(row - NBATCH) * D + col];
-        S[i] = (bf16)f2bf(v * sigmoidf_(v));
-    }
-}
-
-template <int MODE> __device__ __forceinline__ void small_gemm(const bf16* A, const bf16* Bt, int N, int K, int Mtiles, int gw, int NGW, int lane, void* outp, const float* bias) {
+        S[((size_t)(col >> 3) * NMODP + row) * 8 + (col & 7)] = (bf16)f2bf(v * sigmoidf_(v));
+    }
+}
+
+__device__ __forceinline__ size_t cm128(int row, int col) { return ((size_t)(col >> 3) * 128 + row) * 8 + (col & 7); }
+template <int MODE> __device__ __forceinline__ void small_gemm(const bf16* Ac, int RA, const bf16* Bc, int RB, int Ncols, int K, int Mtiles, int gw, int NGW, int lane_, void* outp, const float* bias) {
+    int lane = lane_; asm volatile("" : "+v"(lane));
     const int fr = lane & 15, fq = lane >> 4;
-    const int ntile = Mtiles * (N >> 4);
+    const int ntile = Mtiles * (Ncols >> 4);
     for (int tile = gw; tile < ntile; tile += NGW) {
         const int mt = tile % Mtiles, nt = tile / Mtiles;
-        const bf16* ap = A + (size_t)(mt * 16 + fr) * K + fq * 8;
         const int brow = (MODE == 1 && nt >= 128) ? (nt + 32) * 16 : nt * 16;
-        const bf16* bp = Bt + (size_t)(brow + fr) * K + fq * 8;
+        const bf16* apc = Ac + ((size_t)fq * RA + mt * 16 + fr) * 8; const bf16* bpc = Bc + ((size_t)fq * RB + brow + fr) * 8;
         f32x4 acc = (f32x4){0.f, 0.f, 0.f, 0.f};
 #pragma unroll 8
-        for (int k = 0; k < K; k += 32) { const bf16x8 av = *(const bf16x8*)(ap + k); const bf16x8 bv = *(const bf16x8*)(bp + k); acc = mfma16(av, bv, acc); }
+        for (int k8 = 0; k8 < K / 8; k8 += 4) { const bf16x8 av = *(const bf16x8*)(apc + (size_t)k8 * RA * 8); const bf16x8 bv = *(const bf16x8*)(bpc + (size_t)k8 * RB * 8); acc = mfma16(av, bv, acc); }
         const int col = nt * 16 + fr;
 #pragma unroll
         for (int j = 0; j < 4; ++j) { const int row = mt * 16 + fq * 4 + j; const float v = acc[j];
             if (MODE == 0) { if (row < NMOD) ((float*)outp)[(size_t)row * MODC + col] = v + bias[col]; }
             else if (MODE == 1) ((bf16*)outp)[(size_t)row * NZS + col] = (bf16)f2bf(v);
             else if (MODE == 2) ((float*)outp)[(size_t)row * D + col] = v;
-            else if (MODE == 3) { const float r = fmaxf(v, 0.f); ((bf16*)outp)[(size_t)row * FF + col] = (bf16)f2bf(r * r); }
-            else ((bf16*)outp)[(size_t)row * D + col] = (bf16)f2bf(v); }
+            else { const float r = fmaxf(v, 0.f); ((bf16*)outp)[cm128(row, col)] = (bf16)f2bf(r * r); } }
+    }
+}
+__device__ __forceinline__ void small_gemm_down(const bf16* Ac, const bf16* Bc, unsigned char* lds, int lane, int wave, bf16* outp) {
+    const int fr = lane & 15, fq = lane >> 4, tsel = wave >> 2, kq = wave & 3;
+    f32x4* red = (f32x4*)lds;
+    for (int tp = blockIdx.x; tp < 256; tp += gridDim.x) {
+        const int tile = tp * 2 + tsel, mt = tile & 7, nt = tile >> 3;
+        const bf16* apc = Ac + ((size_t)(kq * 128 + fq) * 128 + mt * 16 + fr) * 8; const bf16* bpc = Bc + ((size_t)(kq * 128 + fq) * D + nt * 16 + fr) * 8;
+        f32x4 acc = (f32x4){0.f, 0.f, 0.f, 0.f};
+#pragma unroll 8
+        for (int k8 = 0; k8 < 128; k8 += 4) { const bf16x8 av = *(const bf16x8*)(apc + (size_t)k8 * 128 * 8); const bf16x8 bv = *(const bf16x8*)(bpc + (size_t)k8 * D * 8); acc = mfma16(av, bv, acc); }
+        red[wave * 64 + lane] = acc;
+        __syncthreads();
+        if (kq == 0) { const f32x4 t = (red[wave * 64 + lane] + red[(wave + 1) * 64 + lane]) + (red[(wave + 2) * 64 + lane] + red[(wave + 3) * 64 + lane]);
+#pragma unroll
+            for (int j = 0; j < 4; ++j) outp[(size_t)(mt * 16 + fq * 4 + j) * D + nt * 16 + fr] = (bf16)f2bf(t[j]); }
+        __syncthreads();
     }
 }
 
@@ -347,6 +367,7 @@
             const f32x4 gp = *(const f32x4*)(a.g_pre1 + col), sh = *(const f32x4*)(md + col), sc = *(const f32x4*)(md + D + col);
             f32x4 h = v[j] * rstd * gp * (sc + 1.f) + sh;
             u32x2 o; o.x = pk2(h[0], h[1]); o.y = pk2(h[2], h[3]); *(u32x2*)(HN + (size_t)row * D + col) = o;
+            if (row >= MP) *(u32x2*)((bf16*)(a.ws + WS_HNS) + cm128(row - MP, col)) = o;
 #pragma unroll
             for (int i = 0; i < 4; ++i) { const f32x4 w0 = wg4[(col + i) * 2], w1 = wg4[(col + i) * 2 + 1]; const float hv = h[i];
                 g0 += hv * w0[0]; g1 += hv * w0[1]; g2 += hv * w0[2]; g3 += hv * w0[3]; g4 += hv * w1[0]; g5 += hv * w1[1]; g6 += hv * w1[2]; g7 += hv * w1[3]; } }
@@ -416,16 +437,17 @@
     }
 }
 
-#define POOL_WLOAD() bf16x8 wa[8]; do { _Pragma("unroll") for (int dt = 0; dt < 8; ++dt) wa[dt] = *(const bf16x8*)(WP + wofs + dt * 2048 + ks * 32); } while (0)
+#define POOL_WLOAD() bf16x8 wa[8]; do { _Pragma("unroll") for (int dt = 0; dt < 8; ++dt) wa[dt] = *(const bf16x8*)(WP + wofs + dt * 128 + ks * 4096); } while (0)
 #define POOL_MMA_STEP() do { _Pragma("unroll") for (int dt = 0; dt < 8; ++dt) acc[dt] = mfma16(wa[dt], pfk, acc[dt]); } while (0)
 #define POOL_STORE(mixrow) do { _Pragma("unroll") for (int dt = 0; dt < 8; ++dt) { const f32x4 sc = *(const f32x4*)(a.pool_scale + gi * 128 + dt * 16 + fq * 4); \
         u32x2 o; o.x = pk2(acc[dt][0] * sc[0], acc[dt][1] * sc[1]); o.y = pk2(acc[dt][2] * sc[2], acc[dt][3] * sc[3]); \
-        *(u32x2*)((bf16*)(a.ws + WS_H) + (size_t)(mixrow) * D + 512 + gi * 128 + dt * 16 + fq * 4) = o; } } while (0)
+        if (SAMPLE_STORE) *(u32x2*)((bf16*)(a.ws + WS_MIXS) + cm128((mixrow), 512 + gi * 128 + dt * 16 + fq * 4)) = o; \
+        else *(u32x2*)((bf16*)(a.ws + WS_H) + (size_t)(mixrow) * D + 512 + gi * 128 + dt * 16 + fq * 4) = o; } } while (0)
 
 template <int WIN> __device__ __forceinline__ void pool_prompt_body(const Args& a, int b, int t0, int gi, int lane_) {
     int lane = lane_; asm volatile("" : "+v"(lane));
     const int fr = lane & 15, fq = lane >> 4, t = t0 + fr;
-    const bf16* Z = (const bf16*)(a.ws + WS_Z); const bf16* WP = (const bf16*)(a.ws + WS_WPOOL) + gi * 16384; const int wofs = fr * 128 + fq * 8;
+    const bf16* Z = (const bf16*)(a.ws + WS_Z); const bf16* WP = (const bf16*)(a.ws + WS_WPOOL) + gi * 16384; const int wofs = (fq * 128 + fr) * 8;
     const float inv = 1.f / (float)min(t + 1, WIN);
     f32x4 acc[8];
 #pragma unroll
@@ -451,6 +473,7 @@
             *(f32x4*)pp = (f32x4){bflo(u0[0]), bfhi(u0[0]), bflo(u0[1]), bfhi(u0[1])}; *(f32x4*)(pp + 4) = (f32x4){bflo(u0[2]), bfhi(u0[2]), bflo(u0[3]), bfhi(u0[3])}; }
         POOL_MMA_STEP();
     }
+    constexpr bool SAMPLE_STORE = false;
     POOL_STORE(b * SEQ + t);
 }
 __device__ __forceinline__ void p2_pool_prompt_job(const Args& a, int job, int lane) {
@@ -462,7 +485,7 @@
 template <int WIN> __device__ __forceinline__ void pool_sample_body(const Args& a, int tile, int gi, int lane_) {
     int lane = lane_; asm volatile("" : "+v"(lane));
     const int fr = lane & 15, fq = lane >> 4, bsi = tile * 16 + fr;
-    const bf16* ZS = (const bf16*)(a.ws + WS_ZS); const bf16* WP = (const bf16*)(a.ws + WS_WPOOL) + gi * 16384; const int wofs = fr * 128 + fq * 8;
+    const bf16* ZS = (const bf16*)(a.ws + WS_ZS); const bf16* WP = (const bf16*)(a.ws + WS_WPOOL) + gi * 16384; const int wofs = (fq * 128 + fr) * 8;
     const float inv = 1.f / (float)WIN;
     f32x4 acc[8];
 #pragma unroll
@@ -483,7 +506,8 @@
         const bf16x8 pfk = as_bf16x8(o);
         POOL_MMA_STEP();
     }
-    POOL_STORE(MP + bsi);
+    constexpr bool SAMPLE_STORE = true;
+    POOL_STORE(bsi);
 }
 __device__ __forceinline__ void p2_pool_sample_job(const Args& a, int job, int lane) {
     const int gi = job & 3, tile = job >> 2;
@@ -529,8 +553,9 @@
         const float h0 = hs[lane], h1 = hs[lane + 64];
         const float rstd = rsqrtf(wave_sum(h0 * h0 + h1 * h1) * (1.f / 128.f) + EPS);
         const float o0 = bf2f(ZS[1024 + h * 128 + lane]), o1 = bf2f(ZS[1024 + h * 128 + 64 + lane]);
-        MIX[(size_t)r * D + h * 128 + lane] = (bf16)f2bf(h0 * rstd * a.g_head[lane] * sigmoidf_(o0));
-        MIX[(size_t)r * D + h * 128 + 64 + lane] = (bf16)f2bf(h1 * rstd * a.g_head[lane + 64] * sigmoidf_(o1));
+        bf16* MIXS = (bf16*)(a.ws + WS_MIXS);
+        MIXS[cm128(bs, h * 128 + lane)] = (bf16)f2bf(h0 * rstd * a.g_head[lane] * sigmoidf_(o0));
+        MIXS[cm128(bs, h * 128 + 64 + lane)] = (bf16)f2bf(h1 * rstd * a.g_head[lane + 64] * sigmoidf_(o1));
     }
     for (int idx = tid; idx < 15 * 128; idx += 512) { const int i = idx >> 7, cc = h * 128 + (idx & 127);
         a.out[O_PS + (size_t)(bs * 15 + i) * 512 + cc] = i < 14 ? a.state_pool[(size_t)(bs * 15 + i + 1) * 512 + cc] : bf2f(ZS[1536 + cc]); }
@@ -666,7 +691,8 @@
         for (int j = 0; j < 4; ++j) { const int col = j * 256 + lane * 4;
             const f32x4 gp = *(const f32x4*)(a.g_pre2 + col), sh = *(const f32x4*)(md + 3 * D + col), sc = *(const f32x4*)(md + 4 * D + col);
             const f32x4 h = x1[j] * rstd2 * gp * (sc + 1.f) + sh;
-            u32x2 o; o.x = pk2(h[0], h[1]); o.y = pk2(h[2], h[3]); *(u32x2*)(HN + (size_t)row * D + col) = o; }
+            u32x2 o; o.x = pk2(h[0], h[1]); o.y = pk2(h[2], h[3]); *(u32x2*)(HN + (size_t)row * D + col) = o;
+            if (row >= MP) *(u32x2*)((bf16*)(a.ws + WS_HNS) + cm128(row - MP, col)) = o; }
     }
 }
 
@@ -787,9 +813,9 @@
     if (IN(0)) phase0(a, lds, gw, NGW, lane, wave);
     SEAM(0);
     PRE(1) {
-        if (IN(1)) small_gemm<0>((const bf16*)(ws + WS_SILU), (const bf16*)(ws + WS_WADA), MODC, D, NMODP / 16, gw, NGW, lane, ws + WS_MOD, a.b_ada);
-        GSYNC(); }
-    if (IN(1)) small_gemm<0>((const bf16*)(ws + WS_SILU), (const bf16*)(ws + WS_WADA), MODC, D, NMODP / 16, gw, NGW, lane, ws + WS_MOD, a.b_ada);
+        if (IN(1)) small_gemm<0>((const bf16*)(ws + WS_SILU), NMODP, (const bf16*)(ws + WS_WADA), MODC, MODC, D, NMODP / 16, gw, NGW, lane, ws + WS_MOD, a.b_ada);
+        GSYNC(); }
+    if (IN(1)) small_gemm<0>((const bf16*)(ws + WS_SILU), NMODP, (const bf16*)(ws + WS_WADA), MODC, MODC, D, NMODP / 16, gw, NGW, lane, ws + WS_MOD, a.b_ada);
     SEAM(1);
     PRE(2) {
         if (IN(2)) phase1a(a, lds, gw, NGW, lane, tid);
@@ -804,7 +830,7 @@
             { pg8::Gemm g{(const bf16*)(ws + WS_WIN) + (size_t)2048 * D, (const bf16*)(ws + WS_H), 1024, MP, D}; pg8::StaticOrder S; S.init(1024, MP, G, (int)blockIdx.x);
               pg8::EpiB16CM E{(bf16*)(ws + WS_ZT), ZTR};
               pg8::gemm_phase<pg8::EpiB16CM, pg8::StaticOrder, false, true>(ldsl, g, S, E); }
-            small_gemm<1>((const bf16*)(ws + WS_H) + (size_t)MP * D, (const bf16*)(ws + WS_WIN), NZS, D, MS / 16, gw, NGW, lane, ws + WS_ZS, nullptr);
+            small_gemm<1>((const bf16*)(ws + WS_HNS), 128, (const bf16*)(ws + WS_WINC), 3072, NZS, D, MS / 16, gw, NGW, lane, ws + WS_ZS, nullptr);
         }
         GSYNC(); }
     if (IN(3)) {
@@ -814,7 +840,7 @@
         { pg8::Gemm g{(const bf16*)(ws + WS_WIN) + (size_t)2048 * D, (const bf16*)(ws + WS_H), 1024, MP, D}; pg8::StaticOrder S; S.init(1024, MP, G, (int)blockIdx.x);
           pg8::EpiB16CM E{(bf16*)(ws + WS_ZT), ZTR};
           pg8::gemm_phase<pg8::EpiB16CM, pg8::StaticOrder, false, true>(ldsl, g, S, E); }
-        small_gemm<1>((const bf16*)(ws + WS_H) + (size_t)MP * D, (const bf16*)(ws + WS_WIN), NZS, D, MS / 16, gw, NGW, lane, ws + WS_ZS, nullptr);
+        small_gemm<1>((const bf16*)(ws + WS_HNS), 128, (const bf16*)(ws + WS_WINC), 3072, NZS, D, MS / 16, gw, NGW, lane, ws + WS_ZS, nullptr);
     }
     SEAM(3);
     PRE(4) {
@@ -837,14 +863,14 @@
             pg8::Gemm g{(const bf16*)(ws + WS_H), (const bf16*)(ws + WS_WOUT), MP, D, D}; pg8::StaticOrder S; S.init(MP, D, G, (int)blockIdx.x);
             pg8::EpiF32 E{(float*)(ws + WS_T1), D};
             pg8::gemm_phase<pg8::EpiF32, pg8::StaticOrder, false, true>(ldsl, g, S, E);
-            small_gemm<2>((const bf16*)(ws + WS_H) + (size_t)MP * D, (const bf16*)(ws + WS_WOUT), D, D, MS / 16, gw, NGW, lane, (float*)(ws + WS_T1) + (size_t)MP * D, nullptr);
+            small_gemm<2>((const bf16*)(ws + WS_MIXS), 128, (const bf16*)(ws + WS_WOUTC), D, D, D, MS / 16, gw, NGW, lane, (float*)(ws + WS_T1) + (size_t)MP * D, nullptr);
         }
         GSYNC(); }
     if (IN(7)) {
         pg8::Gemm g{(const bf16*)(ws + WS_H), (const bf16*)(ws + WS_WOUT), MP, D, D}; pg8::StaticOrder S; S.init(MP, D, G, (int)blockIdx.x);
         pg8::EpiF32 E{(float*)(ws + WS_T1), D};
         pg8::gemm_phase<pg8::EpiF32, pg8::StaticOrder, false, true>(ldsl, g, S, E);
-        small_gemm<2>((const bf16*)(ws + WS_H) + (size_t)MP * D, (const bf16*)(ws + WS_WOUT), D, D, MS / 16, gw, NGW, lane, (float*)(ws + WS_T1) + (size_t)MP * D, nullptr);
+        small_gemm<2>((const bf16*)(ws + WS_MIXS), 128, (const bf16*)(ws + WS_WOUTC), D, D, D, MS / 16, gw, NGW, lane, (float*)(ws + WS_T1) + (size_t)MP * D, nullptr);
     }
     SEAM(7);
     PRE(8) {
@@ -857,14 +883,14 @@
             pg8::Gemm g{(const bf16*)(ws + WS_H), (const bf16*)(ws + WS_WUP), MP, FF, D}; pg8::StaticOrder S; S.init(MP, FF, G, (int)blockIdx.x);
             pg8::EpiB16<1> E{(bf16*)(ws + WS_F), FF};
             pg8::gemm_phase<pg8::EpiB16<1>, pg8::StaticOrder, true, true>(ldsl, g, S, E);
-            small_gemm<3>((const bf16*)(ws + WS_H) + (size_t)MP * D, (const bf16*)(ws + WS_WUP), FF, D, MS / 16, gw, NGW, lane, (bf16*)(ws + WS_F) + (size_t)MP * FF, nullptr);
+            small_gemm<3>((const bf16*)(ws + WS_HNS), 128, (const bf16*)(ws + WS_WUPC), FF, FF, D, MS / 16, gw, NGW, lane, ws + WS_FS, nullptr);
         }
         GSYNC(); }
     if (IN(9)) {
         pg8::Gemm g{(const bf16*)(ws + WS_H), (const bf16*)(ws + WS_WUP), MP, FF, D}; pg8::StaticOrder S; S.init(MP, FF, G, (int)blockIdx.x);
         pg8::EpiB16<1> E{(bf16*)(ws + WS_F), FF};
         pg8::gemm_phase<pg8::EpiB16<1>, pg8::StaticOrder, true, true>(ldsl, g, S, E);
-        small_gemm<3>((const bf16*)(ws + WS_H) + (size_t)MP * D, (const bf16*)(ws + WS_WUP), FF, D, MS / 16, gw, NGW, lane, (bf16*)(ws + WS_F) + (size_t)MP * FF, nullptr);
+        small_gemm<3>((const bf16*)(ws + WS_HNS), 128, (const bf16*)(ws + WS_WUPC), FF, FF, D, MS / 16, gw, NGW, lane, ws + WS_FS, nullptr);
     }
     SEAM(9);
     PRE(10) {
@@ -872,14 +898,14 @@
             pg8::Gemm g{(const bf16*)(ws + WS_F), (const bf16*)(ws + WS_WDN), MP, D, FF}; pg8::StaticOrder S; S.init(MP, D, G, (int)blockIdx.x);
             pg8::EpiB16<0> E{(bf16*)(ws + WS_T2), D};
             pg8::gemm_phase<pg8::EpiB16<0>, pg8::StaticOrder, false, true>(ldsl, g, S, E);
-            small_gemm<4>((const bf16*)(ws + WS_F) + (size_t)MP * FF, (const bf16*)(ws + WS_WDN), D, FF, MS / 16, gw, NGW, lane, (bf16*)(ws + WS_T2) + (size_t)MP * D, nullptr);
+            small_gemm_down((const bf16*)(ws + WS_FS), (const bf16*)(ws + WS_WDNC), lds, lane, wave, (bf16*)(ws + WS_T2) + (size_t)MP * D);
         }
         GSYNC(); }
     if (IN(10)) {
         pg8::Gemm g{(const bf16*)(ws + WS_F), (const bf16*)(ws + WS_WDN), MP, D, FF}; pg8::StaticOrder S; S.init(MP, D, G, (int)blockIdx.x);
         pg8::EpiB16<0> E{(bf16*)(ws + WS_T2), D};
         pg8::gemm_phase<pg8::EpiB16<0>, pg8::StaticOrder, false, true>(ldsl, g, S, E);
-        small_gemm<4>((const bf16*)(ws + WS_F) + (size_t)MP * FF, (const bf16*)(ws + WS_WDN), D, FF, MS / 16, gw, NGW, lane, (bf16*)(ws + WS_T2) + (size_t)MP * D, nullptr);
+        small_gemm_down((const bf16*)(ws + WS_FS), (const bf16*)(ws + WS_WDNC), lds, lane, wave, (bf16*)(ws + WS_T2) + (size_t)MP * D);
     }
     SEAM(10);
     if (IN(11)) phase9(a, gw, NGW, lane);
```

Result: faster. 735.6 us (-10.2%).
